# Optimization experiments

Measured on AMD Instinct MI355X. Metric: run time of the kernel, lower is better.

## Reference

```python
"""Hybrid decoder block: one sandwich-normalised mixer sub-layer with two parallel
causal token-mixer branches (Griffin RG-LRU recurrence and Diff-Transformer
differential attention, NoPE). Both branches carry a Mamba-style SiLU gate
path, are projected to D_MODEL, merged by per-channel sigmoid gates computed
from the normalised input, then sent through one output projection.

Inputs:  x (BATCH, SEQ, D_MODEL) float32 plus per-layer parameters stacked on a
         leading DEPTH axis.
Output:  (BATCH, SEQ, D_MODEL)
"""
import math
import jax, jax.numpy as jnp
from jax import lax
import numpy as np

D_MODEL = 1024
BATCH = 8
SEQ = 4096
DEPTH = 1

D_RNN = D_MODEL
RNN_BLOCKS = 16
RNN_BLOCK = D_RNN // RNN_BLOCKS
CONV_WIDTH = 4
LRU_C = 8.0
N_HEADS = 8
HEAD_DIM = D_MODEL // (2 * N_HEADS)
V_DIM = 2 * HEAD_DIM
D_QK = N_HEADS * 2 * HEAD_DIM
D_ATTN = N_HEADS * V_DIM
Q_BLOCK = 128
SPLIT_SIZES = (D_RNN, D_RNN, D_QK, D_QK, D_ATTN, D_ATTN, 2 * D_MODEL)
D_IN_TOTAL = sum(SPLIT_SIZES)
NORM_EPS = 1e-6


def lambda_init(layer_idx):
    return 0.8 - 0.6 * math.exp(-0.3 * layer_idx)


def rmsnorm(x, g):
    xf = x.astype(jnp.float32)
    y = xf * lax.rsqrt(jnp.mean(xf * xf, axis=-1, keepdims=True) + NORM_EPS)
    return (y * g.astype(jnp.float32)).astype(x.dtype)


def causal_depthwise_conv(x, w, b):
    S = x.shape[1]
    xp = jnp.pad(x, ((0, 0), (CONV_WIDTH - 1, 0), (0, 0)))
    y = xp[:, 0:S] * w[0]
    for tap in range(1, CONV_WIDTH):
        y = y + xp[:, tap:tap + S] * w[tap]
    return y + b


def rg_lru(x, wa, ba, wx, bx, a_param):
    B, S, _ = x.shape
    xf = x.astype(jnp.float32)
    xb = xf.reshape(B, S, RNN_BLOCKS, RNN_BLOCK)
    r = jax.nn.sigmoid(jnp.einsum('bsgi,gij->bsgj', xb, wa.astype(jnp.float32)) + ba).reshape(B, S, D_RNN)
    i = jax.nn.sigmoid(jnp.einsum('bsgi,gij->bsgj', xb, wx.astype(jnp.float32)) + bx).reshape(B, S, D_RNN)
    log_a = -LRU_C * r * jax.nn.softplus(-a_param.astype(jnp.float32))
    a = jnp.exp(log_a)
    b = jnp.sqrt(-jnp.expm1(2.0 * log_a)) * (i * xf)

    def combine(left, right):
        a1, b1 = left
        a2, b2 = right
        return a1 * a2, a2 * b1 + b2

    _, h = lax.associative_scan(combine, (a, b), axis=1)
    return h.astype(x.dtype)


def diff_attention(q, k, v, lam):
    S = q.shape[1]
    scale = HEAD_DIM ** -0.5
    outs = []
    for qb in range(S // Q_BLOCK):
        q0 = qb * Q_BLOCK
        q1 = q0 + Q_BLOCK
        s = jnp.einsum('bqhcd,bkhcd->bhcqk', q[:, q0:q1], k[:, :q1]).astype(jnp.float32) * scale
        mask = (q0 + jnp.arange(Q_BLOCK))[:, None] >= jnp.arange(q1)[None, :]
        s = jnp.where(mask, s, -jnp.inf)
        p = jax.nn.softmax(s, axis=-1)
        w = p[:, :, 0] - lam * p[:, :, 1]
        outs.append(jnp.einsum('bhqk,bkhe->bqhe', w.astype(v.dtype), v[:, :q1]))
    return jnp.concatenate(outs, axis=1)


def setup_inputs(seed: int = 0) -> dict:
    key = jax.random.key(seed)
    ks = jax.random.split(key, 24)
    f32 = jnp.float32
    nrm = lambda k, shape, s: jax.random.normal(k, shape, f32) * s
    x = jax.random.normal(ks[0], (BATCH, SEQ, D_MODEL), f32)
    pre_g = 1.0 + nrm(ks[1], (DEPTH, D_MODEL), 0.02)
    post_g = 1.0 + nrm(ks[2], (DEPTH, D_MODEL), 0.02)
    w_in = nrm(ks[3], (DEPTH, D_MODEL, D_IN_TOTAL), D_MODEL ** -0.5)
    conv_w = nrm(ks[4], (DEPTH, CONV_WIDTH, D_RNN), CONV_WIDTH ** -0.5)
    conv_b = nrm(ks[5], (DEPTH, D_RNN), 0.01)
    lru_wa = nrm(ks[6], (DEPTH, RNN_BLOCKS, RNN_BLOCK, RNN_BLOCK), RNN_BLOCK ** -0.5)
    lru_ba = nrm(ks[7], (DEPTH, RNN_BLOCKS, RNN_BLOCK), 0.01)
    lru_wx = nrm(ks[8], (DEPTH, RNN_BLOCKS, RNN_BLOCK, RNN_BLOCK), RNN_BLOCK ** -0.5)
    lru_bx = nrm(ks[9], (DEPTH, RNN_BLOCKS, RNN_BLOCK), 0.01)
    r0 = jax.random.uniform(ks[10], (DEPTH, D_RNN), f32, 0.9, 0.999)
    s0 = r0 ** (1.0 / LRU_C)
    lru_a = jnp.log(s0) - jnp.log1p(-s0)
    attn_lq1 = nrm(ks[11], (DEPTH, HEAD_DIM), 0.1)
    attn_lk1 = nrm(ks[12], (DEPTH, HEAD_DIM), 0.1)
    attn_lq2 = nrm(ks[13], (DEPTH, HEAD_DIM), 0.1)
    attn_lk2 = nrm(ks[14], (DEPTH, HEAD_DIM), 0.1)
    subln_g = 1.0 + nrm(ks[15], (DEPTH, V_DIM), 0.02)
    w_br_rnn = nrm(ks[16], (DEPTH, D_RNN, D_MODEL), D_RNN ** -0.5)
    w_br_attn = nrm(ks[17], (DEPTH, D_ATTN, D_MODEL), D_ATTN ** -0.5)
    w_out = nrm(ks[18], (DEPTH, D_MODEL, D_MODEL), D_MODEL ** -0.5)
    return {"x": x, "pre_g": pre_g, "post_g": post_g, "w_in": w_in,
            "conv_w": conv_w, "conv_b": conv_b, "lru_wa": lru_wa, "lru_ba": lru_ba,
            "lru_wx": lru_wx, "lru_bx": lru_bx, "lru_a": lru_a,
            "attn_lq1": attn_lq1, "attn_lk1": attn_lk1, "attn_lq2": attn_lq2,
            "attn_lk2": attn_lk2, "subln_g": subln_g, "w_br_rnn": w_br_rnn,
            "w_br_attn": w_br_attn, "w_out": w_out}


def reference(x, pre_g, post_g, w_in, conv_w, conv_b, lru_wa, lru_ba, lru_wx, lru_bx,
              lru_a, attn_lq1, attn_lk1, attn_lq2, attn_lk2, subln_g, w_br_rnn,
              w_br_attn, w_out):
    B, S, _ = x.shape
    split_points = [int(v) for v in np.cumsum(SPLIT_SIZES)[:-1]]
    h = x
    for l in range(DEPTH):
        u = rmsnorm(h, pre_g[l])
        z = jnp.einsum('bsd,df->bsf', u, w_in[l])
        xr, zr, q, k, v, za, gm = jnp.split(z, split_points, axis=-1)

        xc = causal_depthwise_conv(xr, conv_w[l], conv_b[l])
        y_r = rg_lru(xc, lru_wa[l], lru_ba[l], lru_wx[l], lru_bx[l], lru_a[l]) * jax.nn.silu(zr)

        lam_init = lambda_init(l)
        lam = (jnp.exp(jnp.sum(attn_lq1[l] * attn_lk1[l]).astype(jnp.float32))
               - jnp.exp(jnp.sum(attn_lq2[l] * attn_lk2[l]).astype(jnp.float32)) + lam_init)
        qh = q.reshape(B, S, N_HEADS, 2, HEAD_DIM)
        kh = k.reshape(B, S, N_HEADS, 2, HEAD_DIM)
        vh = v.reshape(B, S, N_HEADS, V_DIM)
        o = diff_attention(qh, kh, vh, lam)
        o = rmsnorm(o, subln_g[l]) * (1.0 - lam_init)
        y_a = o.reshape(B, S, D_ATTN) * jax.nn.silu(za)

        g_r, g_a = jnp.split(jax.nn.sigmoid(gm), 2, axis=-1)
        m = (g_r * jnp.einsum('bse,ed->bsd', y_r, w_br_rnn[l])
             + g_a * jnp.einsum('bse,ed->bsd', y_a, w_br_attn[l]))
        y = jnp.einsum('bsd,de->bse', m, w_out[l])
        h = h + rmsnorm(y, post_g[l])
    return h
```

## Files before the change

### kernel.hip

```cpp
#include <hip/hip_runtime.h>
#include <hip/hip_cooperative_groups.h>
#include <cstdio>
#include <cstdint>
__device__ __forceinline__ int lane_id_() { return (int)__builtin_amdgcn_mbcnt_hi(~0u, __builtin_amdgcn_mbcnt_lo(~0u, 0u)); }
namespace pg8 {
#define PG8_LAS __attribute__((address_space(3)))
typedef unsigned short bf16_t;
typedef short bf16x8 __attribute__((ext_vector_type(8)));
typedef float f32x4 __attribute__((ext_vector_type(4)));
typedef unsigned u32x4 __attribute__((ext_vector_type(4)));
constexpr int BM = 256, BK = 64, HALF = 128, HTB = HALF * BK * 2  , STAGE_BYTES = 8 * HTB, NXCD = 8, WGM = 8;

__host__ __device__ __forceinline__ int lds_byte(int r, int c) { const int st = (r >> 4) * 2 + (c >> 5), rr = r & 15, cc = c & 31, ob = rr * 64 + cc * 2; return st * 1024 + (ob ^ (((ob >> 9) & 1) << 5)); }
__host__ __device__ __forceinline__ void stage_rc(int b, int& R, int& C) { const int st = b / 1024, sb = b % 1024, swz = sb ^ (((sb >> 9) & 1) << 5); R = (st >> 1) * 16 + swz / 64; C = (st & 1) * 32 + (swz % 64) / 2; }
__host__ __device__ __forceinline__ int perm32(int rho) { const int n = rho >> 4, i = rho & 15; return 8 * (i >> 2) + 4 * n + (i & 3); }

struct Unit { int pm, pn; };
struct Gemm { const bf16_t* A; const bf16_t* Bt; int M, N, K; };

struct StaticOrder {
    int nM, nN, nwg, G, c;
    __host__ __device__ void init(int M, int N, int G_, int c_) { nM = M / BM; nN = N / BM; nwg = nM * nN; G = G_; c = c_; }
    __host__ __device__ bool next(int i, Unit& u) const {
        const long L = (long)i * G + c; if (L >= nwg) return false;
        int wgid = (int)L; { const int q = nwg / NXCD, r = nwg % NXCD, xcd = wgid % NXCD, off = wgid / NXCD; wgid = (xcd < r ? xcd * (q + 1) : r * (q + 1) + (xcd - r) * q) + off; }
        const int nig = WGM * nN, gid = wgid / nig, fm = gid * WGM, gsz = (nM - fm) < WGM ? (nM - fm) : WGM;
        u.pm = fm + ((wgid % nig) % gsz); u.pn = (wgid % nig) / gsz; return true;
    }
    __device__ __forceinline__ void a_ready(const Unit&) const {}
    __device__ __forceinline__ void done(const Unit&) const {}
};

__device__ __forceinline__ unsigned cvt_pk_bf16(float lo, float hi) { unsigned r; asm volatile("v_cvt_pk_bf16_f32 %0, %1, %2" : "=v"(r) : "v"(lo), "v"(hi)); return r; }
typedef float f32x2 __attribute__((ext_vector_type(2)));
__device__ __forceinline__ float bf_lo(unsigned w) { return __builtin_bit_cast(float, w << 16); }
__device__ __forceinline__ float bf_hi(unsigned w) { return __builtin_bit_cast(float, w & 0xffff0000u); }
__device__ __forceinline__ float sigmoid_f(float v) { return __builtin_amdgcn_rcpf(1.0f + __builtin_amdgcn_exp2f(-1.4426950408889634f * v)); }
struct EpiSplit {
    static constexpr bool PERM = true, AFTER_DRAIN = false;
    bf16_t* O; size_t split_stride; unsigned acts; float scl;
    __device__ __forceinline__ void operator()(const f32x4 (&acc)[2][2][4][2], const Unit& u, int wr, int wc, int fr, int fq) const {
        const int row0 = u.pm * BM + wr * 64 + fr; int colt = u.pn * BM; const int t = colt >> 10; bf16_t* base = O + (size_t)t * split_stride; colt -= t << 10;
        const int act = (int)((acts >> (4 * t)) & 15u);
        const int col0 = colt + wc * 32 + 8 * fq;
#pragma unroll
        for (int ai = 0; ai < 2; ++ai)
#pragma unroll
            for (int m = 0; m < 4; ++m) { bf16_t* rowp = base + (size_t)(row0 + ai * HALF + m * 16) * 1024 + col0;
#pragma unroll
                for (int bj = 0; bj < 2; ++bj) { f32x4 v0 = acc[ai][bj][m][0], v1 = acc[ai][bj][m][1];
                    if (act == 1) {
#pragma unroll
                        for (int e = 0; e < 4; ++e) { v0[e] = v0[e] * sigmoid_f(v0[e]); v1[e] = v1[e] * sigmoid_f(v1[e]); }
                    } else if (act == 2) {
#pragma unroll
                        for (int e = 0; e < 4; ++e) { v0[e] = sigmoid_f(v0[e]); v1[e] = sigmoid_f(v1[e]); }
                    } else if (act == 3) { v0 = v0 * scl; v1 = v1 * scl; }
                    u32x4 w; w.x = cvt_pk_bf16(v0[0], v0[1]); w.y = cvt_pk_bf16(v0[2], v0[3]); w.z = cvt_pk_bf16(v1[0], v1[1]); w.w = cvt_pk_bf16(v1[2], v1[3]);
                    *(u32x4*)(rowp + bj * HALF) = w; } }
    }
};
template <bool ACCUM> struct EpiGate {
    static constexpr bool PERM = true, AFTER_DRAIN = false;
    const bf16_t* G; bf16_t* Mb;
    __device__ __forceinline__ void operator()(const f32x4 (&acc)[2][2][4][2], const Unit& u, int wr, int wc, int fr, int fq) const {
        const int row0 = u.pm * BM + wr * 64 + fr, col0 = u.pn * BM + wc * 32 + 8 * fq;
#pragma unroll
        for (int ai = 0; ai < 2; ++ai)
#pragma unroll
            for (int m = 0; m < 4; ++m) { const size_t off = (size_t)(row0 + ai * HALF + m * 16) * 1024 + col0;
#pragma unroll
                for (int bj = 0; bj < 2; ++bj) { const f32x4 a0 = acc[ai][bj][m][0], a1 = acc[ai][bj][m][1];
                    const u32x4 g = *(const u32x4*)(G + off + bj * HALF);
                    f32x4 v0, v1;
                    v0[0] = bf_lo(g.x) * a0[0]; v0[1] = bf_hi(g.x) * a0[1]; v0[2] = bf_lo(g.y) * a0[2]; v0[3] = bf_hi(g.y) * a0[3];
                    v1[0] = bf_lo(g.z) * a1[0]; v1[1] = bf_hi(g.z) * a1[1]; v1[2] = bf_lo(g.w) * a1[2]; v1[3] = bf_hi(g.w) * a1[3];
                    if (ACCUM) { const u32x4 o = *(const u32x4*)(Mb + off + bj * HALF);
                        v0[0] += bf_lo(o.x); v0[1] += bf_hi(o.x); v0[2] += bf_lo(o.y); v0[3] += bf_hi(o.y);
                        v1[0] += bf_lo(o.z); v1[1] += bf_hi(o.z); v1[2] += bf_lo(o.w); v1[3] += bf_hi(o.w); }
                    u32x4 w; w.x = cvt_pk_bf16(v0[0], v0[1]); w.y = cvt_pk_bf16(v0[2], v0[3]); w.z = cvt_pk_bf16(v1[0], v1[1]); w.w = cvt_pk_bf16(v1[2], v1[3]);
                    *(u32x4*)(Mb + off + bj * HALF) = w; } }
    }
};
struct EpiF32Stats {
    static constexpr bool PERM = false, AFTER_DRAIN = false;
    float* Y; float* stats;
    __device__ __forceinline__ void operator()(const f32x4 (&acc)[2][2][4][2], const Unit& u, int wr, int wc, int fr, int fq) const {
        const int col0 = u.pn * BM + wc * 32 + 4 * fq;
#pragma unroll
        for (int ai = 0; ai < 2; ++ai)
#pragma unroll
            for (int m = 0; m < 4; ++m) { const int r = u.pm * BM + ai * HALF + wr * 64 + m * 16 + fr; const size_t off = (size_t)r * 1024 + col0; float s = 0.f;
#pragma unroll
                for (int bj = 0; bj < 2; ++bj)
#pragma unroll
                    for (int n = 0; n < 2; ++n) { const f32x4 x = acc[ai][bj][m][n]; *(f32x4*)(Y + off + bj * HALF + n * 16) = x; s += (x[0] * x[0] + x[1] * x[1]) + (x[2] * x[2] + x[3] * x[3]); }
                s += __shfl_xor(s, 16); s += __shfl_xor(s, 32);
                if (fq == 0) stats[(size_t)r * 16 + u.pn * 4 + wc] = s; }
    }
};
template <class Epi, class Sched, bool ALIGN_EPI = false, bool SP2 = false>
__device__ __forceinline__ void gemm_phase(PG8_LAS unsigned char* lds, const Gemm g, const Sched& S, const Epi& E, const int wave_) {
    const int lane = lane_id_(), wid = wave_, tid = wid * 64 + lane, wr = wid >> 2, wc = wid & 3, fr = lane & 15, fq = lane >> 4;
    const int K = g.K, nt = K / BK;
    unsigned voffA[2], voffB[2];
#pragma unroll
    for (int i = 0; i < 2; ++i) { int R, C; stage_rc(tid * 16 + i * 8192, R, C); const int Rb = Epi::PERM ? ((R & ~31) + perm32(R & 31)) : R;
        voffA[i] = (unsigned)(R * K + C) * 2u; voffB[i] = (unsigned)(Rb * K + C) * 2u; }
    const size_t kstep = (size_t)(BK * 2);
    const size_t hstep = (size_t)HALF * K * 2;
    const size_t tstep = 2 * hstep;
    const unsigned ldsw = (unsigned)wid * 1024u;
    const int aoff = lds_byte(wr * 64 + fr, fq * 8), boff = lds_byte(wc * 32 + fr, fq * 8);
#define PG8_SA(b, h) (((b) * 2 + (h)) * HTB)
#define PG8_SB(b, h) ((4 + (b) * 2 + (h)) * HTB)
#define PG8_STAGE(bufoff, gbase, voff) do { _Pragma("unroll") for (int _i = 0; _i < 2; ++_i) \
        __builtin_amdgcn_global_load_lds((const unsigned*)((const char*)(gbase) + (voff)[_i]), (PG8_LAS unsigned*)(lds + (bufoff) + ldsw + _i * 8192), 16, 0, 0); } while (0)
#define PG8_LDA(dst, b, h) do { _Pragma("unroll") for (int m = 0; m < 4; ++m) _Pragma("unroll") for (int k = 0; k < 2; ++k) dst[m][k] = *(const PG8_LAS bf16x8*)(lds + PG8_SA(b, h) + aoff + m * 2048 + k * 1024); } while (0)
#define PG8_LDB(dst, b, h) do { _Pragma("unroll") for (int n = 0; n < 2; ++n) _Pragma("unroll") for (int k = 0; k < 2; ++k) dst[n][k] = *(const PG8_LAS bf16x8*)(lds + PG8_SB(b, h) + boff + n * 2048 + k * 1024); } while (0)
#define PG8_MMA(ai, bj, At, Bt) do { __builtin_amdgcn_s_setprio(1); _Pragma("unroll") for (int m = 0; m < 4; ++m) _Pragma("unroll") for (int n = 0; n < 2; ++n) _Pragma("unroll") for (int k = 0; k < 2; ++k) \
        acc[ai][bj][m][n] = __builtin_amdgcn_mfma_f32_16x16x32_bf16(Bt[n][k], At[m][k], acc[ai][bj][m][n], 0, 0, 0); __builtin_amdgcn_s_setprio(0); } while (0)
#define PG8_WAIT_V(n) asm volatile("s_waitcnt vmcnt(" #n ")" ::: "memory")
#define PG8_WAIT_L(n) asm volatile("s_waitcnt lgkmcnt(" #n ")" ::: "memory")
#define PG8_BAR __builtin_amdgcn_s_barrier()
#define PG8_SCHED __builtin_amdgcn_sched_barrier(0)
    Unit cur, nxt; int ui = 0;
    if (!S.next(0, cur)) return;
    f32x4 acc[2][2][4][2];
#pragma unroll
    for (int a = 0; a < 2; ++a)
#pragma unroll
        for (int b = 0; b < 2; ++b)
#pragma unroll
            for (int m = 0; m < 4; ++m)
#pragma unroll
                for (int n = 0; n < 2; ++n) acc[a][b][m][n] = (f32x4){0.f, 0.f, 0.f, 0.f};
    bf16x8 At[4][2], B0[2][2], B1[2][2];
    const char* cA = (const char*)g.A + (size_t)cur.pm * tstep; const char* cB = (const char*)g.Bt + (size_t)cur.pn * tstep;
    S.a_ready(cur);
    if constexpr (SP2) {
        PG8_STAGE(PG8_SB(0, 0), cB, voffB); PG8_STAGE(PG8_SB(0, 1), cB + hstep, voffB); PG8_STAGE(PG8_SA(0, 0), cA, voffA); PG8_STAGE(PG8_SA(0, 1), cA + hstep, voffA);
        if (wr == 1) PG8_BAR;
        PG8_WAIT_V(2); PG8_BAR;
        PG8_STAGE(PG8_SB(1, 0), cB + kstep, voffB); PG8_STAGE(PG8_SA(1, 0), cA + kstep, voffA); PG8_STAGE(PG8_SB(1, 1), cB + hstep + kstep, voffB);
        PG8_WAIT_V(6); PG8_BAR;
    } else {
        PG8_STAGE(PG8_SB(0, 0), cB, voffB); PG8_STAGE(PG8_SA(0, 0), cA, voffA); PG8_STAGE(PG8_SB(0, 1), cB + hstep, voffB); PG8_STAGE(PG8_SA(0, 1), cA + hstep, voffA);
        if (wr == 1) PG8_BAR;
        PG8_WAIT_V(4); PG8_BAR;
        PG8_STAGE(PG8_SB(1, 0), cB + kstep, voffB); PG8_STAGE(PG8_SA(1, 0), cA + kstep, voffA); PG8_STAGE(PG8_SB(1, 1), cB + hstep + kstep, voffB);
        PG8_WAIT_V(6); PG8_BAR;
    }
    for (;;) {
        const bool has_next = S.next(ui + 1, nxt);
        const char* nA = has_next ? (const char*)g.A + (size_t)nxt.pm * tstep : cA; const char* nB = has_next ? (const char*)g.Bt + (size_t)nxt.pn * tstep : cB;
        for (int t = 0; t < nt; t += 2) {
            const bool last = (t == nt - 2);
            const char* a1 = cA + (size_t)(t + 1) * kstep;
            const char* a2 = last ? nA : cA + (size_t)(t + 2) * kstep; const char* b2 = last ? nB : cB + (size_t)(t + 2) * kstep;
            const char* a3 = a2 + kstep; const char* b3 = b2 + kstep;
            if (last && has_next) S.a_ready(nxt);
            if constexpr (SP2) {
            PG8_LDB(B0, 0, 0); PG8_LDB(B1, 0, 1); PG8_SCHED; PG8_LDA(At, 0, 0); PG8_STAGE(PG8_SA(1, 1), a1 + hstep, voffA);
            PG8_WAIT_V(8); PG8_WAIT_L(0); PG8_BAR; PG8_MMA(0, 0, At, B0); PG8_MMA(0, 1, At, B1); PG8_BAR; PG8_SCHED;
            PG8_LDA(At, 0, 1); PG8_STAGE(PG8_SB(0, 0), b2, voffB); PG8_STAGE(PG8_SB(0, 1), b2 + hstep, voffB); PG8_STAGE(PG8_SA(0, 0), a2, voffA);
            PG8_WAIT_V(8); PG8_WAIT_L(0); PG8_BAR; PG8_MMA(1, 0, At, B0); PG8_MMA(1, 1, At, B1); PG8_BAR; PG8_SCHED;
            PG8_LDB(B0, 1, 0); PG8_LDB(B1, 1, 1); PG8_SCHED; PG8_LDA(At, 1, 0); PG8_STAGE(PG8_SA(0, 1), a2 + hstep, voffA);
            PG8_WAIT_V(8); PG8_WAIT_L(0); PG8_BAR; PG8_MMA(0, 0, At, B0); PG8_MMA(0, 1, At, B1); PG8_BAR; PG8_SCHED;
            PG8_LDA(At, 1, 1); PG8_STAGE(PG8_SB(1, 0), b3, voffB); PG8_STAGE(PG8_SB(1, 1), b3 + hstep, voffB); PG8_STAGE(PG8_SA(1, 0), a3, voffA);
            PG8_WAIT_V(8); PG8_WAIT_L(0); PG8_BAR; PG8_MMA(1, 0, At, B0); PG8_MMA(1, 1, At, B1); PG8_BAR; PG8_SCHED;
            } else {
            PG8_LDB(B0, 0, 0); PG8_SCHED; PG8_LDA(At, 0, 0); PG8_STAGE(PG8_SA(1, 1), a1 + hstep, voffA);
            PG8_WAIT_L(8); PG8_BAR; PG8_WAIT_L(0); PG8_MMA(0, 0, At, B0); PG8_BAR; PG8_SCHED;
            PG8_LDB(B1, 0, 1); PG8_STAGE(PG8_SB(0, 0), b2, voffB);
            PG8_BAR; PG8_WAIT_L(0); PG8_MMA(0, 1, At, B1); PG8_BAR;
            PG8_LDA(At, 0, 1); PG8_STAGE(PG8_SA(0, 0), a2, voffA);
            PG8_BAR; PG8_WAIT_L(0); PG8_MMA(1, 0, At, B0); PG8_BAR; PG8_SCHED;
            PG8_STAGE(PG8_SB(0, 1), b2 + hstep, voffB);
            PG8_WAIT_V(6); PG8_BAR; PG8_MMA(1, 1, At, B1); PG8_BAR;
            PG8_LDB(B0, 1, 0); PG8_SCHED; PG8_LDA(At, 1, 0); PG8_STAGE(PG8_SA(0, 1), a2 + hstep, voffA);
            PG8_WAIT_L(8); PG8_BAR; PG8_WAIT_L(0); PG8_MMA(0, 0, At, B0); PG8_BAR; PG8_SCHED;
            PG8_LDB(B1, 1, 1); PG8_STAGE(PG8_SB(1, 0), b3, voffB);
            PG8_BAR; PG8_WAIT_L(0); PG8_MMA(0, 1, At, B1); PG8_BAR;
            PG8_LDA(At, 1, 1); PG8_STAGE(PG8_SA(1, 0), a3, voffA);
            PG8_BAR; PG8_WAIT_L(0); PG8_MMA(1, 0, At, B0); PG8_BAR; PG8_SCHED;
            PG8_STAGE(PG8_SB(1, 1), b3 + hstep, voffB);
            PG8_WAIT_V(6); PG8_BAR; PG8_MMA(1, 1, At, B1); PG8_BAR;
            }
        }
        if constexpr (ALIGN_EPI) { if (wr == 0) PG8_BAR; }
        if constexpr (!Epi::AFTER_DRAIN) { E(acc, cur, wr, wc, fr, fq); S.done(cur); }
        if (!has_next) break;
#pragma unroll
        for (int a = 0; a < 2; ++a)
#pragma unroll
            for (int b = 0; b < 2; ++b)
#pragma unroll
                for (int m = 0; m < 4; ++m)
#pragma unroll
                    for (int n = 0; n < 2; ++n) acc[a][b][m][n] = (f32x4){0.f, 0.f, 0.f, 0.f};
        cur = nxt; cA = nA; cB = nB; ++ui;
        if constexpr (ALIGN_EPI) { if (wr == 1) PG8_BAR; }
    }
    PG8_WAIT_V(0);
    if constexpr (!ALIGN_EPI) { if (wr == 0) PG8_BAR; }
    PG8_BAR;
    if constexpr (Epi::AFTER_DRAIN) { E.fused(acc, cur, wr, wc, fr, fq, lds, wid, lane); S.done(cur); }
#undef PG8_SA
#undef PG8_SB
#undef PG8_STAGE
#undef PG8_LDA
#undef PG8_LDB
#undef PG8_MMA
#undef PG8_WAIT_V
#undef PG8_WAIT_L
#undef PG8_BAR
#undef PG8_SCHED
}
}

#ifndef PG8_SP2
#define PG8_SP2 true
#endif
#ifndef PG8_ALIGN
#define PG8_ALIGN true
#endif
#include <hip/hip_bf16.h>
#include <cmath>
#include <hip/hip_bf16.h>
#include <cmath>
namespace attn_body {
using bf16=__hip_bfloat16;
using bf16x8=__attribute__((ext_vector_type(8)))short;
using s16x4=__attribute__((ext_vector_type(4)))short;
using f32x16=__attribute__((ext_vector_type(16)))float;
using u32x4=__attribute__((ext_vector_type(4)))unsigned;
constexpr int BATCH=8,NHEAD=16,SEQ=4096,D=64,DM=NHEAD*D,OPITCH=2048;
constexpr int NW=8,QBLK=32,QB=QBLK*NW,KVBLK=64,NQB=SEQ/QB;
constexpr int ATTN_PITCH=DM, ATTN_UNIT_ROWS=QB;
__device__ __forceinline__ int crow(int r,int hi){return (r&3)+8*(r>>2)+4*hi;}
#define SBAR() __builtin_amdgcn_sched_barrier(0)
__device__ __forceinline__ void cmask(f32x16&p0,f32x16&p1,int jb,int qrel,int hi){
  const float NEG=-INFINITY; int kb=64*jb+4*hi;
  #pragma unroll
  for(int r=0;r<16;++r){int kv=kb+(r&3)+8*(r>>2); if(kv>qrel)p0[r]=NEG; if(kv+32>qrel)p1[r]=NEG;}
}

constexpr int NSLOT=3, SLOTB=8192;
constexpr int LDS_K=0, LDS_V=NSLOT*SLOTB, LDS_WS=2*NSLOT*SLOTB, LDS_OST=LDS_WS+NW*64*4, LDS_BYTES=LDS_OST+NW*4096;
constexpr float C2=0.125f*1.4426950408889634f;
__device__ __forceinline__ void glds16(const void*gsrc,unsigned lds_dst){unsigned keep;
  asm volatile("s_mov_b32 %0, m0\n\ts_mov_b32 m0, %2\n\ts_nop 0\n\tglobal_load_lds_dwordx4 %1, off\n\ts_mov_b32 m0, %0":"=&s"(keep):"v"(gsrc),"s"(lds_dst):"memory");}
__device__ __forceinline__ float max3f(float a,float b,float c){float r;asm("v_max3_f32 %0, %1, %2, %3":"=v"(r):"v"(a),"v"(b),"v"(c));return r;}
__device__ __forceinline__ float max2f(float a,float b){float r;asm("v_max_f32_e32 %0, %1, %2":"=v"(r):"v"(a),"v"(b));return r;}
__device__ __forceinline__ float fadd_s(float a,float b){float r;asm("v_add_f32_e32 %0, %1, %2":"=v"(r):"v"(a),"v"(b));return r;}
__device__ __forceinline__ float fsub_s(float a,float b){float r;asm("v_sub_f32_e32 %0, %1, %2":"=v"(r):"v"(a),"v"(b));return r;}
typedef float f32x2_t __attribute__((ext_vector_type(2))); typedef __bf16 bf16x2_t __attribute__((ext_vector_type(2)));
__device__ __forceinline__ unsigned cvtpk_s(float lo,float hi){f32x2_t v={lo,hi};bf16x2_t b=__builtin_convertvector(v,bf16x2_t);return __builtin_bit_cast(unsigned,b);}
#define WAIT_BAR(N) asm volatile("s_waitcnt vmcnt(" #N ") lgkmcnt(0)\n\ts_barrier":::"memory")

__device__ __forceinline__ void qkt(f32x16&p0,f32x16&p1,const char*Kslot,const bf16x8*qr,const f32x16&negm,int r32,int hi){
  const char*kb=Kslot+hi*1024+r32*16;
  #pragma unroll
  for(int d0=0;d0<4;++d0){
    const bf16x8 b0=*reinterpret_cast<const bf16x8*>(kb+d0*2048);
    const bf16x8 b1=*reinterpret_cast<const bf16x8*>(kb+d0*2048+512);
    if(d0==0){p0=__builtin_amdgcn_mfma_f32_32x32x16_bf16(b0,qr[0],negm,0,0,0);p1=__builtin_amdgcn_mfma_f32_32x32x16_bf16(b1,qr[0],negm,0,0,0);}
    else{p0=__builtin_amdgcn_mfma_f32_32x32x16_bf16(b0,qr[d0],p0,0,0,0);p1=__builtin_amdgcn_mfma_f32_32x32x16_bf16(b1,qr[d0],p1,0,0,0);}}
}
typedef __attribute__((address_space(3))) const char* lds_cptr;
typedef short v4i16_t __attribute__((ext_vector_type(4)));
__device__ __forceinline__ void kload8(bf16x8*kf,lds_cptr kp){
  kf[0]=*(const __attribute__((address_space(3))) bf16x8*)(kp);      kf[1]=*(const __attribute__((address_space(3))) bf16x8*)(kp+512);
  kf[2]=*(const __attribute__((address_space(3))) bf16x8*)(kp+2048); kf[3]=*(const __attribute__((address_space(3))) bf16x8*)(kp+2560);
  kf[4]=*(const __attribute__((address_space(3))) bf16x8*)(kp+4096); kf[5]=*(const __attribute__((address_space(3))) bf16x8*)(kp+4608);
  kf[6]=*(const __attribute__((address_space(3))) bf16x8*)(kp+6144); kf[7]=*(const __attribute__((address_space(3))) bf16x8*)(kp+6656);
}
__device__ __forceinline__ void kload2(bf16x8*kf,lds_cptr kp,int j){ kf[2*j]=*(const __attribute__((address_space(3))) bf16x8*)(kp+j*2048); kf[2*j+1]=*(const __attribute__((address_space(3))) bf16x8*)(kp+j*2048+512); }
__device__ __forceinline__ s16x4 vtr(lds_cptr p){ return __builtin_bit_cast(s16x4,__builtin_amdgcn_ds_read_tr16_b64_v4i16((__attribute__((address_space(3))) v4i16_t*)p)); }
__device__ __forceinline__ float rowmax(const f32x16&p0,const f32x16&p1){
  float a=max3f(p0[0],p0[1],p1[0]),b=max3f(p0[2],p0[3],p1[1]);a=max3f(a,p1[2],p1[3]);
  #pragma unroll
  for(int r=4;r<16;r+=4){a=max3f(a,p0[r],p0[r+1]);b=max3f(b,p0[r+2],p0[r+3]);a=max3f(a,p1[r],p1[r+1]);b=max3f(b,p1[r+2],p1[r+3]);}
  const float m=max2f(a,b);
  auto rr=__builtin_amdgcn_permlane32_swap(__float_as_uint(m),__float_as_uint(m),false,false);
  return max2f(__uint_as_float(rr[0]),__uint_as_float(rr[1]));
}
__device__ __forceinline__ void pv(f32x16*o,int vb,bf16x8 pa0,bf16x8 pa1,bf16x8 pa2,bf16x8 pa3){
  #pragma unroll
  for(int d0=0;d0<2;++d0){s16x4 lo[4],hi[4];
    #pragma unroll
    for(int ks=0;ks<4;++ks){
      asm volatile("ds_read_b64_tr_b16 %0,%1 offset:%c2":"=&v"(lo[ks]):"v"(vb),"i"(d0*4096+ks*1024):"memory");
      asm volatile("ds_read_b64_tr_b16 %0,%1 offset:%c2":"=&v"(hi[ks]):"v"(vb),"i"(d0*4096+ks*1024+512):"memory");}
    asm volatile("s_waitcnt lgkmcnt(0)":::"memory");SBAR();
    #define PK(k) (bf16x8){lo[k][0],lo[k][1],lo[k][2],lo[k][3],hi[k][0],hi[k][1],hi[k][2],hi[k][3]}
    o[d0]=__builtin_amdgcn_mfma_f32_32x32x16_bf16(pa0,PK(0),o[d0],0,0,0);
    o[d0]=__builtin_amdgcn_mfma_f32_32x32x16_bf16(pa1,PK(1),o[d0],0,0,0);
    o[d0]=__builtin_amdgcn_mfma_f32_32x32x16_bf16(pa2,PK(2),o[d0],0,0,0);
    o[d0]=__builtin_amdgcn_mfma_f32_32x32x16_bf16(pa3,PK(3),o[d0],0,0,0);
    #undef PK
  }
}

#ifndef ATTN_STORE16
#define ATTN_STORE16(p,v) (*(u32x4*)(p)=(v))
#endif
template<int THRL> __device__ __forceinline__ void attn_unit(int b,int h,int vh,int qb,const bf16*Q,const bf16*__restrict__ K,const bf16*__restrict__ V,bf16*O,char*shm,const int wave_){
  const int lane=lane_id_(),r32=lane&31,hi=lane>>5; const int wid=wave_; const int tid=wid*64+lane;
  const long rowbase=(long)b*SEQ; const int q0=qb*QB;
  const bf16*Qw=Q+(rowbase+q0+wid*QBLK)*DM+h*D;
  const bf16*Kh=K+rowbase*DM+h*D,*Vh=V+rowbase*DM+(h>>1)*128+vh*64;
  const unsigned lds0=(unsigned)(uintptr_t)shm;
  float*wsf=(float*)(shm+LDS_WS)+wid*64;
  const bf16*ksrc=Kh+(long)lane*DM+wid*8;
  const bf16*vsrc=Vh+(long)(16*(wid&3)+(lane>>2))*DM+(wid>>2)*32+(lane&3)*8;
  const unsigned kdst=lds0+LDS_K+wid*1024, vdst=lds0+LDS_V+wid*1024;
  #define DMA_K(t,slot) glds16(ksrc+(long)(t)*KVBLK*DM,(unsigned)__builtin_amdgcn_readfirstlane(kdst+(slot)))
  #define DMA_V(t,slot) glds16(vsrc+(long)(t)*KVBLK*DM,(unsigned)__builtin_amdgcn_readfirstlane(vdst+(slot)))
  const char*Kbase=shm+LDS_K; bf16x8 kf[8];
  const lds_cptr shm3=(lds_cptr)shm; const lds_cptr kp0=shm3+LDS_K+hi*1024+r32*16; const lds_cptr vp0=shm3+LDS_V+((lane>>4)&1)*32+(lane&3)*8+(4*hi+((lane&15)>>2))*64;
  const int NT=(q0+QB)/KVBLK;
  DMA_K(0,0);DMA_V(0,0);DMA_K(1,SLOTB);
  bf16x8 qr[4];
  #pragma unroll
  for(int d0=0;d0<4;++d0)qr[d0]=*reinterpret_cast<const bf16x8*>(&Qw[(long)r32*DM+d0*16+hi*8]);
  float mhat=0.f,l_reg=0.f;f32x16 o[2];o[0]=f32x16{};o[1]=f32x16{};f32x16 negm=f32x16{};asm volatile("":"+v"(negm));
  const int qrel=wid*QBLK+r32;
  #define CMASK(P0,P1,t) do{int jb_=(t)-(NT-4); if(jb_>=0)cmask(P0,P1,jb_,qrel,hi);}while(0)
  bool resc=false;
  #define START(P0,P1) do{ const float rm=rowmax(P0,P1); resc=false; \
    { const float dl=rm; mhat=fadd_s(mhat,dl); \
      _Pragma("unroll") for(int r=0;r<16;++r){P0[r]=fsub_s(P0[r],dl);P1[r]=fsub_s(P1[r],dl);} \
      _Pragma("unroll") for(int r=0;r<16;++r)negm[r]=-mhat; asm volatile("":"+v"(negm)); } \
    _Pragma("unroll") for(int r=0;r<16;++r)P0[r]=__builtin_amdgcn_exp2f(P0[r]); }while(0)
  #define RESC() do{ if(resc){ asm volatile("s_waitcnt lgkmcnt(0)":::"memory"); \
      _Pragma("unroll") for(int d_=0;d_<2;++d_) _Pragma("unroll") for(int r=0;r<16;++r)o[d_][r]*=wsf[crow(r,hi)]; } }while(0)
  f32x16 pA0,pA1,pB0,pB1;
  int sl_prev=0,sl_cur=0,sl_next=SLOTB;
  #define ROT() do{sl_prev=sl_cur;sl_cur=sl_next;sl_next=(sl_next==(NSLOT-1)*SLOTB)?0:sl_next+SLOTB;}while(0)
  DMA_K(2,2*SLOTB);
  WAIT_BAR(3);
  qkt(pA0,pA1,Kbase,qr,negm,r32,hi);asm volatile("s_nop 15\n\ts_nop 7":"+v"(pA0),"+v"(pA1));CMASK(pA0,pA1,0);
  START(pA0,pA1);
  _Pragma("unroll") for(int r=0;r<16;++r)pA1[r]=__builtin_amdgcn_exp2f(pA1[r]);
  WAIT_BAR(0);
  DMA_K(3,0);DMA_V(1,SLOTB);
  ROT();
  kload8(kf,kp0+sl_cur);
  WAIT_BAR(2);
  s16x4 vlo[8],vhi[8]; u32x4 pw0,pw1,pw2,pw3;
  #define PKW(P,B) cvtpk_s(P[B],P[B+1])
  #define PAF(k) __builtin_bit_cast(bf16x8,pw##k)
  #define VFR(i) (bf16x8){vlo[i][0],vlo[i][1],vlo[i][2],vlo[i][3],vhi[i][0],vhi[i][1],vhi[i][2],vhi[i][3]}
  #define PIN(x) asm volatile("":"+v"(x))
  #define MX3(a,b,c) __builtin_fmaxf(__builtin_fmaxf((a),(b)),(c))
  #define GAPA(MF,A0,A1,A2,A3,W0,W1,PW) do{ MF; sacc+=A0; sacc+=A1; sacc+=A2; sacc+=A3; PIN(sacc); W0; W1; PIN(PW); SBAR(); }while(0)
  #define EX(v) __builtin_amdgcn_exp2f(v)
  #define GAPB(MF,X,B) do{ MF; X[B]=EX(X[B]); X[B+1]=EX(X[B+1]); X[B+2]=EX(X[B+2]); X[B+3]=EX(X[B+3]); PIN(X); SBAR(); }while(0)
  #define VRD(i) do{ vlo[i]=vtr(vp_+(((i)>>2)*4096+((i)&3)*1024)); vhi[i]=vtr(vp_+(((i)>>2)*4096+((i)&3)*1024+512)); }while(0)
  #define KRD(G,j) do{ if(G){ kload2(kf,kp0+sl_next,j); SBAR(); } }while(0)
  #define STEP(C0,C1,P0,P1,t,GK,GV,GL) do{ SBAR(); \
    const lds_cptr vp_=vp0+sl_prev; \
    VRD(0); SBAR(); float sacc=(P0[0]+P0[1]); \
    GAPA(C0=__builtin_amdgcn_mfma_f32_32x32x16_bf16(kf[0],qr[0],negm,0,0,0), P0[2],P0[3],P0[4],P0[5],     pw0[0]=PKW(P0,0), pw0[1]=PKW(P0,2), pw0); \
    GAPA(C1=__builtin_amdgcn_mfma_f32_32x32x16_bf16(kf[1],qr[0],negm,0,0,0), P0[6],P0[7],P0[8],P0[9],     pw0[2]=PKW(P0,4), pw0[3]=PKW(P0,6), pw0); \
    VRD(4); SBAR(); GAPA(C0=__builtin_amdgcn_mfma_f32_32x32x16_bf16(kf[2],qr[1],C0,0,0,0),   P0[10],P0[11],P0[12],P0[13], pw1[0]=PKW(P0,8), pw1[1]=PKW(P0,10), pw1); \
    GAPA(C1=__builtin_amdgcn_mfma_f32_32x32x16_bf16(kf[3],qr[1],C1,0,0,0),   P0[14],P0[15],P1[0],P1[1],   pw1[2]=PKW(P0,12),pw1[3]=PKW(P0,14), pw1); \
    VRD(1); SBAR(); GAPA(C0=__builtin_amdgcn_mfma_f32_32x32x16_bf16(kf[4],qr[2],C0,0,0,0),   P1[2],P1[3],P1[4],P1[5],     pw2[0]=PKW(P1,0), pw2[1]=PKW(P1,2), pw2); \
    GAPA(C1=__builtin_amdgcn_mfma_f32_32x32x16_bf16(kf[5],qr[2],C1,0,0,0),   P1[6],P1[7],P1[8],P1[9],     pw2[2]=PKW(P1,4), pw2[3]=PKW(P1,6), pw2); \
    VRD(5); SBAR(); GAPA(C0=__builtin_amdgcn_mfma_f32_32x32x16_bf16(kf[6],qr[3],C0,0,0,0),   P1[10],P1[11],P1[12],P1[13], pw3[0]=PKW(P1,8), pw3[1]=PKW(P1,10), pw3); \
    GAPA(C1=__builtin_amdgcn_mfma_f32_32x32x16_bf16(kf[7],qr[3],C1,0,0,0),   P1[14],P1[15],0.f,0.f,       pw3[2]=PKW(P1,12),pw3[3]=PKW(P1,14), pw3); \
    l_reg+=sacc; \
    if(GK){DMA_K((t)+3,sl_cur);} if(GV){DMA_V((t)+1,sl_next);} \
    CMASK(C0,C1,t); \
    { float a=MX3(C0[0],C0[1],C1[0]),b=MX3(C0[2],C0[3],C1[1]); a=MX3(a,C1[2],C1[3]); \
      _Pragma("unroll") for(int r=4;r<16;r+=4){a=MX3(a,C0[r],C0[r+1]);b=MX3(b,C0[r+2],C0[r+3]);a=MX3(a,C1[r],C1[r+1]);b=MX3(b,C1[r+2],C1[r+3]);} \
      float rm=__builtin_fmaxf(a,b); { auto rr=__builtin_amdgcn_permlane32_swap(__float_as_uint(rm),__float_as_uint(rm),false,false); rm=__builtin_fmaxf(__uint_as_float(rr[0]),__uint_as_float(rr[1])); } \
      resc=false; \
      if(__builtin_expect(__any(rm>(float)THRL),0)){ const float dl=__builtin_fmaxf(rm,0.f); mhat+=dl; \
        _Pragma("unroll") for(int r=0;r<16;++r){C0[r]-=dl;C1[r]-=dl;} \
        _Pragma("unroll") for(int r=0;r<16;++r)negm[r]=-mhat; asm volatile("":"+v"(negm)); \
        const float f=__builtin_amdgcn_exp2f(-dl); l_reg*=f; { int l2_=lane_id_(); asm volatile("":"+v"(l2_)); if(l2_<32)((float*)(shm+LDS_WS))[wid*64+l2_]=f; } resc=true; } } \
    SBAR(); \
    VRD(2); SBAR(); GAPB(o[0]=__builtin_amdgcn_mfma_f32_32x32x16_bf16(PAF(0),VFR(0),o[0],0,0,0), C0,0); \
    VRD(6); SBAR(); GAPB(o[1]=__builtin_amdgcn_mfma_f32_32x32x16_bf16(PAF(0),VFR(4),o[1],0,0,0), C0,4); \
    VRD(3); SBAR(); KRD(GL,0); GAPB(o[0]=__builtin_amdgcn_mfma_f32_32x32x16_bf16(PAF(1),VFR(1),o[0],0,0,0), C0,8); \
    VRD(7); SBAR(); KRD(GL,1); GAPB(o[1]=__builtin_amdgcn_mfma_f32_32x32x16_bf16(PAF(1),VFR(5),o[1],0,0,0), C0,12); \
    KRD(GL,2); GAPB(o[0]=__builtin_amdgcn_mfma_f32_32x32x16_bf16(PAF(2),VFR(2),o[0],0,0,0), C1,0); \
    KRD(GL,3); GAPB(o[1]=__builtin_amdgcn_mfma_f32_32x32x16_bf16(PAF(2),VFR(6),o[1],0,0,0), C1,4); \
    GAPB(o[0]=__builtin_amdgcn_mfma_f32_32x32x16_bf16(PAF(3),VFR(3),o[0],0,0,0), C1,8); \
    GAPB(o[1]=__builtin_amdgcn_mfma_f32_32x32x16_bf16(PAF(3),VFR(7),o[1],0,0,0), C1,12); \
    }while(0)
  int t=1;
  #undef CMASK
  #define CMASK(P0,P1,t) do{}while(0)
  for(;t+5<NT;t+=2){
    STEP(pB0,pB1,pA0,pA1,t,true,true,true);     WAIT_BAR(2); RESC(); ROT();
    STEP(pA0,pA1,pB0,pB1,t+1,true,true,true);   WAIT_BAR(2); RESC(); ROT();
  }
  #undef CMASK
  #define CMASK(P0,P1,t) do{int jb_=(t)-(NT-4); if(jb_>=0)cmask(P0,P1,jb_,qrel,hi);}while(0)
  #define ENDW(tt) do{ if((tt)+3<NT){WAIT_BAR(2);} else if((tt)+2<NT){WAIT_BAR(1);} else {WAIT_BAR(0);} }while(0)
  for(;t+1<NT;t+=2){
    STEP(pB0,pB1,pA0,pA1,t,(t+3<NT),(t+1<NT),(t+1<NT));       ENDW(t);   RESC(); ROT();
    STEP(pA0,pA1,pB0,pB1,t+1,(t+4<NT),(t+2<NT),(t+2<NT));     ENDW(t+1); RESC(); ROT();
  }
  STEP(pB0,pB1,pA0,pA1,NT-1,false,false,false); RESC();
  { float sacc=pB0[0]+pB0[1]; _Pragma("unroll") for(int r=2;r<16;++r)sacc+=pB0[r]; _Pragma("unroll") for(int r=0;r<16;++r)sacc+=pB1[r]; l_reg+=sacc;
    pw0=(u32x4){PKW(pB0,0),PKW(pB0,2),PKW(pB0,4),PKW(pB0,6)};pw1=(u32x4){PKW(pB0,8),PKW(pB0,10),PKW(pB0,12),PKW(pB0,14)};pw2=(u32x4){PKW(pB1,0),PKW(pB1,2),PKW(pB1,4),PKW(pB1,6)};pw3=(u32x4){PKW(pB1,8),PKW(pB1,10),PKW(pB1,12),PKW(pB1,14)};
    SBAR(); pv(o,(int)(unsigned long)(vp0+sl_cur),PAF(0),PAF(1),PAF(2),PAF(3)); }
  #undef PKW
  #undef PAF
  #undef VFR
  #undef PIN
  #undef MX3
  #undef GAPA
  #undef GAPB
  #undef EX
  #undef VRD
  #undef KRD
  #undef STEP
  #undef ENDW
  {auto rr=__builtin_amdgcn_permlane32_swap(__float_as_uint(l_reg),__float_as_uint(l_reg),false,false);l_reg=__uint_as_float(rr[0])+__uint_as_float(rr[1]);}
  if(hi==0)wsf[32+r32]=l_reg;asm volatile("s_waitcnt lgkmcnt(0)":::"memory");
  float rli[16];
  #pragma unroll
  for(int r=0;r<16;++r)rli[r]=__builtin_amdgcn_rcpf(wsf[32+crow(r,hi)]);
  bf16*Ow=O+(rowbase+q0+wid*QBLK)*OPITCH+h*128+vh*64;
  { bf16*stg=(bf16*)(shm+LDS_OST)+wid*2048;
    #pragma unroll
    for(int r=0;r<16;++r){const int orow=crow(r,hi);
      #pragma unroll
      for(int d0=0;d0<2;++d0)stg[orow*64+d0*32+r32]=__float2bfloat16(o[d0][r]*rli[r]);}
    asm volatile("s_waitcnt lgkmcnt(0)":::"memory");
    #pragma unroll
    for(int i=0;i<4;++i){const int row=i*8+(lane>>3),ch=lane&7; const u32x4 v=*(const u32x4*)(stg+row*64+ch*8); ATTN_STORE16(Ow+(long)row*OPITCH+ch*8,v);} }
  asm volatile("s_waitcnt lgkmcnt(0)\n\ts_barrier":::"memory");
  #undef DMA_K
  #undef DMA_V
  #undef CMASK
  #undef START
  #undef RESC
  #undef ROT
}
constexpr int ATTN_LDS_BYTES=LDS_BYTES;
struct AttnTensors { const bf16* Q; const bf16* K; const bf16* V; bf16* O; };
struct AttnUnit { int bh; int vh; int qb; };
struct StaticOrder {
  int vcu, G;
  __device__ __forceinline__ explicit StaticOrder(int vcu_,int G_):vcu(vcu_),G(G_){}
  __device__ __forceinline__ bool next(int i,AttnUnit&u)const{ const int s=vcu+(i>>4)*G; if(s>=BATCH*NHEAD*2)return false; u.bh=s>>1; u.vh=s&1; const int j=i&15; u.qb=(j&1)?(j>>1):(NQB-1-(j>>1)); return true; }
};
template<class Sched,int THRL=8> __device__ __forceinline__ void attn_phase(char*lds,const AttnTensors&T,const Sched&S,const int wave_){
  AttnUnit u;
  for(int i=0;S.next(i,u);++i){ attn_unit<THRL>(u.bh/NHEAD,u.bh%NHEAD,u.vh,u.qb,T.Q,T.K,T.V,T.O,lds,wave_); }
}
#undef SBAR
#undef WAIT_BAR
}
#define GAS __attribute__((address_space(1)))
#define LAS __attribute__((address_space(3)))
#define XB_TMO      128
#define XB_XCNT(j)  (256  + 64 * (j))
#define XB_XSUB(j)  (1280 + 64 * (j))
#define XB_XGEN(j)  (2304 + 64 * (j))
#define XB_TOP      3328
#define XB_TOPGEN   3392
#define XCD_BAR_WORDS 3456
#define XB_SPIN_CAP (1u << 18)

__device__ __forceinline__ unsigned xb_ld(unsigned* p)              { return __hip_atomic_load(p, __ATOMIC_RELAXED, __HIP_MEMORY_SCOPE_AGENT); }
__device__ __forceinline__ unsigned xb_add(unsigned* p, unsigned v) { return __hip_atomic_fetch_add(p, v, __ATOMIC_RELAXED, __HIP_MEMORY_SCOPE_AGENT); }
__device__ __forceinline__ unsigned xb_xcc_id() { return (unsigned)__builtin_amdgcn_s_getreg((3 << 11) | 20) & 0xFu; }
#define XB_SPIN(cond, bar) do { unsigned _sp = 0; while (cond) { __builtin_amdgcn_s_sleep(1); \
    if ((++_sp & 255u) == 0u) { if (xb_ld(&(bar)[XB_TMO])) break; if (_sp > XB_SPIN_CAP) { atomicAdd(&(bar)[XB_TMO], 1u); break; } } } } while (0)

struct XcdBarrier {
    unsigned* bar; unsigned x;
    volatile LAS unsigned* st;
};

__device__ __forceinline__ XcdBarrier xcd_barrier_post(unsigned* bar, volatile LAS unsigned* st, const bool lane0w0) {
    XcdBarrier b; b.bar = bar; b.x = xb_xcc_id(); b.st = st;
    if (lane0w0) (void)xb_add(&bar[XB_XCNT(b.x)], 1u);
    return b;
}
__device__ __forceinline__ void xcd_barrier_complete(unsigned* bar, unsigned x, unsigned& nloc, unsigned& nx) {
    const unsigned G = gridDim.x * gridDim.y * gridDim.z;
    unsigned sum, cnt, mine, sp = 0u;
    for (;;) {
        sum = 0u; cnt = 0u; mine = 0u;
#pragma unroll
        for (unsigned j = 0; j < 16; ++j) { const unsigned c = xb_ld(&bar[XB_XCNT(j)]); sum += c; cnt += (c > 0u) ? 1u : 0u; mine = (j == x) ? c : mine; }
        if (sum == G) break;
        __builtin_amdgcn_s_sleep(1);
        if ((++sp & 255u) == 0u) { if (xb_ld(&bar[XB_TMO])) break; if (sp > XB_SPIN_CAP) { atomicAdd(&bar[XB_TMO], 1u); break; } }
    }
    nloc = mine > 0u ? mine : 1u; nx = cnt > 0u ? cnt : 1u;
}

__device__ __forceinline__ void xcd_barrier(const XcdBarrier& b, const bool lane0w0) {
    asm volatile("s_waitcnt vmcnt(0)" ::: "memory");
    __syncthreads();
    if (lane0w0) {
        unsigned* bar = b.bar;
        __builtin_amdgcn_s_waitcnt(0);
        unsigned nloc = b.st[0], nx = b.st[1];
        if (nloc == 0u) { xcd_barrier_complete(bar, b.x, nloc, nx); b.st[0] = nloc; b.st[1] = nx; }
        const unsigned old = xb_add(&bar[XB_XSUB(b.x)], 1u);
        const unsigned gen = old / nloc;
        if (old + 1u == (gen + 1u) * nloc) {
            __builtin_amdgcn_fence(__ATOMIC_RELEASE, "agent");
            asm volatile("s_waitcnt vmcnt(0)" ::: "memory");
            const unsigned og = xb_add(&bar[XB_TOP], 1u);
            const unsigned tg = og / nx;
            if (og + 1u == (tg + 1u) * nx) xb_add(&bar[XB_TOPGEN], 1u);
            else XB_SPIN(xb_ld(&bar[XB_TOPGEN]) == tg, bar);
            __builtin_amdgcn_fence(__ATOMIC_ACQUIRE, "agent");
            xb_add(&bar[XB_XGEN(b.x)], 1u);
            asm volatile("s_waitcnt vmcnt(0)" ::: "memory");
        } else {
            XB_SPIN(xb_ld(&bar[XB_XGEN(b.x)]) == gen, bar);
            __builtin_amdgcn_fence(__ATOMIC_ACQUIRE, "agent");
            asm volatile("s_waitcnt vmcnt(0)" ::: "memory");
        }
    }
    __syncthreads();
}
namespace cg = cooperative_groups;
constexpr int NWAVES = 8;
constexpr int BATCH = 8, SEQ = 4096, D = 1024, M = BATCH * SEQ, NIN = 8192;
constexpr float NORM_EPS = 1e-6f;
constexpr float LAM_INIT = 0.2f;
constexpr size_t MiB = 1u << 20, SLOT = 64 * MiB;
constexpr size_t WS_XR = 0 * SLOT, WS_ZR = 1 * SLOT  , WS_Q = 2 * SLOT  , WS_K = 3 * SLOT  , WS_V = 4 * SLOT  , WS_ZA = 5 * SLOT  , WS_U = 6 * SLOT;
constexpr size_t WS_MISC = 7 * SLOT;
constexpr size_t WS_CTL = WS_MISC, CTL_ZERO_BYTES = 64 * 1024;
constexpr size_t WS_CARRY = WS_MISC + 1 * MiB;
constexpr size_t WS_STATS = WS_MISC + 2 * MiB;
constexpr size_t WS_WIN = WS_MISC + 4 * MiB;
constexpr size_t WS_WR = WS_MISC + 20 * MiB, WS_WA = WS_MISC + 22 * MiB, WS_WO = WS_MISC + 24 * MiB, WS_END = WS_MISC + 26 * MiB;
constexpr int LDS_BYTES = 147456;
constexpr int MISC_OFF = 131072 + 320;

typedef unsigned short bf16;
typedef unsigned v4u __attribute__((ext_vector_type(4)));
typedef float f32x4 __attribute__((ext_vector_type(4)));
typedef float f32x16 __attribute__((ext_vector_type(16)));
typedef short bf16x8 __attribute__((ext_vector_type(8)));
#define LDS_WAIT() asm volatile("s_waitcnt lgkmcnt(0)" ::: "memory")
__device__ __forceinline__ unsigned f2bf(float f) { unsigned u = __builtin_bit_cast(unsigned, f); return (u + 0x7fffu + ((u >> 16) & 1u)) >> 16; }
typedef float f32x2_ __attribute__((ext_vector_type(2))); typedef __bf16 bf16x2_ __attribute__((ext_vector_type(2)));
__device__ __forceinline__ unsigned pk2(float lo, float hi) { f32x2_ v = {lo, hi}; return __builtin_bit_cast(unsigned, __builtin_convertvector(v, bf16x2_)); }
__device__ __forceinline__ float bflo(unsigned w) { return __builtin_bit_cast(float, w << 16); }
__device__ __forceinline__ float bfhi(unsigned w) { return __builtin_bit_cast(float, w & 0xffff0000u); }
__device__ __forceinline__ float sigm(float v) { return __builtin_amdgcn_rcpf(1.0f + __builtin_amdgcn_exp2f(-1.4426950408889634f * v)); }
__device__ __forceinline__ float wave_sum(float v) {
#pragma unroll
    for (int o = 1; o < 64; o <<= 1) v += __shfl_xor(v, o);
    return v;
}

struct Frame {
    LAS unsigned char* lds;
    int wave, vcu, G;
    const float* in[19]; float* out; unsigned char* ws;
};
enum { I_X = 0, I_PREG, I_POSTG, I_WIN, I_CONVW, I_CONVB, I_WA, I_BA, I_WX, I_BX, I_LRUA, I_LQ1, I_LK1, I_LQ2, I_LK2, I_SUBG, I_WBR, I_WBA, I_WOUT };

__device__ __forceinline__ void p0_transpose_item(const float* W, int K, int N, bf16* WT, LAS float* scr, int item, int lane) {
    const int nblk = N / 32, kb = item / nblk, nb = item % nblk, k0 = 64 * kb, n0 = 32 * nb;
#pragma unroll 8
    for (int i = 0; i < 32; ++i) { const int kk = 2 * i + (lane >> 5); scr[kk * 33 + (lane & 31)] = W[(size_t)(k0 + kk) * N + n0 + (lane & 31)]; }
    LDS_WAIT(); asm volatile("" ::: "memory");
    const int c = lane & 7;
#pragma unroll
    for (int j = 0; j < 4; ++j) { const int n = (lane >> 3) + 8 * j; const LAS float* s = scr + (8 * c) * 33 + n;
        v4u o; o.x = pk2(s[0 * 33], s[1 * 33]); o.y = pk2(s[2 * 33], s[3 * 33]); o.z = pk2(s[4 * 33], s[5 * 33]); o.w = pk2(s[6 * 33], s[7 * 33]);
        *(GAS v4u*)(WT + (size_t)(n0 + n) * K + k0 + 8 * c) = o; }
    LDS_WAIT(); asm volatile("" ::: "memory");
}
__device__ __forceinline__ void p0_prologue(Frame& F) {
    LAS float* scr = (LAS float*)(F.lds + F.wave * 16384);
    const int gw = F.vcu * NWAVES + F.wave, NGW = F.G * NWAVES;
    constexpr int I_BIG = (D / 64) * (NIN / 32), I_SM = (D / 64) * (D / 32);
    constexpr int NITEMS = I_BIG + 3 * I_SM;
    for (int it = gw; it < NITEMS; it += NGW) {
        int r = it;
        if (r < I_BIG) { p0_transpose_item(F.in[I_WIN], D, NIN, (bf16*)(F.ws + WS_WIN), scr, r, lane_id_()); continue; } r -= I_BIG;
        if (r < I_SM) { p0_transpose_item(F.in[I_WBR], D, D, (bf16*)(F.ws + WS_WR), scr, r, lane_id_()); continue; } r -= I_SM;
        if (r < I_SM) { p0_transpose_item(F.in[I_WBA], D, D, (bf16*)(F.ws + WS_WA), scr, r, lane_id_()); continue; } r -= I_SM;
        p0_transpose_item(F.in[I_WOUT], D, D, (bf16*)(F.ws + WS_WO), scr, r, lane_id_());
    }
    const GAS f32x4* gp = (const GAS f32x4*)F.in[I_PREG] + lane_id_();
    f32x4 gg[4];
#pragma unroll
    for (int j = 0; j < 4; ++j) gg[j] = gp[64 * j];
    for (int m = gw; m < M; m += NGW) {
        const GAS f32x4* xr = (const GAS f32x4*)(F.in[I_X] + (size_t)m * D) + lane_id_();
        f32x4 v[4]; float s = 0.f;
#pragma unroll
        for (int j = 0; j < 4; ++j) { v[j] = xr[64 * j]; s += (v[j].x * v[j].x + v[j].y * v[j].y) + (v[j].z * v[j].z + v[j].w * v[j].w); }
        const float rstd = 1.0f / sqrtf(wave_sum(s) * (1.f / D) + NORM_EPS);
        GAS unsigned long long* o8 = (GAS unsigned long long*)((bf16*)(F.ws + WS_U) + (size_t)m * D) + lane_id_();
#pragma unroll
        for (int j = 0; j < 4; ++j) { const f32x4 y = v[j] * rstd * gg[j]; o8[64 * j] = (unsigned long long)pk2(y.x, y.y) | ((unsigned long long)pk2(y.z, y.w) << 32); }
    }
}

constexpr int SC_WFRAG = 0;
constexpr int SC_CONV = 16384;
constexpr int SC_WAVE = 16384 + 2048, SC_WAVE_BYTES = 5120 + 4608;
__device__ __forceinline__ int crow16(int r, int hi) { return (r & 3) + 8 * (r >> 2) + 4 * hi; }
template <bool PASS2> __device__ __forceinline__ void scan_phase(Frame& F) {
    const int lane = lane_id_(), tid_ = F.wave * 64 + lane, r32 = lane & 31, hi = lane >> 5;
    LAS unsigned char* const lw = F.lds + SC_WAVE + F.wave * SC_WAVE_BYTES;
    LAS unsigned char* const lz = lw + 5120;
    const LAS float* const lc = (const LAS float*)(F.lds + SC_CONV);
    const bf16* XR = (const bf16*)(F.ws + WS_XR); bf16* ZR = (bf16*)(F.ws + WS_ZR);
    float* carry = (float*)(F.ws + WS_CARRY);
    for (int wi = F.vcu; wi < BATCH * 16 * 2; wi += F.G) {
        const int b = wi >> 5, g = (wi >> 1) & 15, half = wi & 1, sc = half * 8 + F.wave, c0 = g * 64;
        __syncthreads();
        for (int idx = tid_; idx < 1024; idx += NWAVES * 64) {
            const int mat = idx >> 9, f = (idx >> 6) & 7, kk = f >> 1, nt = f & 1, ln = idx & 63, n = 32 * nt + (ln & 31), kb = 16 * kk + 8 * (ln >> 5);
            const float* W = F.in[mat ? I_WX : I_WA] + (size_t)(g * 64 + kb) * 64 + n;
            v4u o; o.x = pk2(W[0], W[64]); o.y = pk2(W[128], W[192]); o.z = pk2(W[256], W[320]); o.w = pk2(W[384], W[448]);
            *(LAS v4u*)(F.lds + SC_WFRAG + idx * 16) = o;
        }
        if (tid_ < 320) { const int tap = tid_ >> 6, ch = tid_ & 63; ((LAS float*)(F.lds + SC_CONV))[tid_] = (tap < 4) ? F.in[I_CONVW][tap * D + c0 + ch] : F.in[I_CONVB][c0 + ch]; }
        __syncthreads();
        float cba[2], cbx[2], ckc[2], H[2], P[2];
#pragma unroll
        for (int nt = 0; nt < 2; ++nt) { const int c = c0 + 32 * nt + r32; cba[nt] = F.in[I_BA][c]; cbx[nt] = F.in[I_BX][c];
            ckc[nt] = -8.0f * 1.4426950408889634f * log1pf(expf(-F.in[I_LRUA][c])); H[nt] = 0.f; P[nt] = 1.f; }
        if (PASS2) {
            for (int j0 = 0; j0 < sc; j0 += 8) {
                float2 ab[8][2];
#pragma unroll
                for (int jj = 0; jj < 8; ++jj)
#pragma unroll
                    for (int nt = 0; nt < 2; ++nt) ab[jj][nt] = *(const float2*)(carry + ((size_t)(b * 16 + ((j0 + jj) & 15)) * D + c0 + 32 * nt + r32) * 2);
#pragma unroll
                for (int jj = 0; jj < 8; ++jj) if (j0 + jj < sc) {
#pragma unroll
                    for (int nt = 0; nt < 2; ++nt) H[nt] = ab[jj][nt].x * H[nt] + ab[jj][nt].y; }
            }
        }
        bf16x8 idf[4];
#pragma unroll
        for (int kk = 0; kk < 4; ++kk) { const int d = (32 * (kk >> 1) + r32) - (16 * kk + 8 * hi); v4u w;
            w.x = (d == 0 ? 0x3F80u : 0u) | (d == 1 ? 0x3F800000u : 0u); w.y = (d == 2 ? 0x3F80u : 0u) | (d == 3 ? 0x3F800000u : 0u);
            w.z = (d == 4 ? 0x3F80u : 0u) | (d == 5 ? 0x3F800000u : 0u); w.w = (d == 6 ? 0x3F80u : 0u) | (d == 7 ? 0x3F800000u : 0u);
            idf[kk] = __builtin_bit_cast(bf16x8, w); }
        v4u nx[5], nz[4];
#define SC_LOAD(T0) do { _Pragma("unroll") for (int i = 0; i < 5; ++i) { const int row = i * 8 + (lane >> 3), ch = lane & 7, t = (T0) - 3 + row; \
                nx[i] = (v4u){0u, 0u, 0u, 0u}; if (row < 35 && t >= 0) nx[i] = *(const GAS v4u*)(XR + (size_t)(b * SEQ + t) * D + c0 + ch * 8); } \
            if (PASS2) { _Pragma("unroll") for (int i = 0; i < 4; ++i) { const int row = i * 8 + (lane >> 3), ch = lane & 7; \
                nz[i] = *(const GAS v4u*)(ZR + (size_t)(b * SEQ + (T0) + row) * D + c0 + ch * 8); } } } while (0)
        SC_LOAD(sc * 256);
        for (int sub = 0; sub < 8; ++sub) {
            const int t0 = sc * 256 + sub * 32;
#pragma unroll
            for (int i = 0; i < 5; ++i) { const int row = i * 8 + (lane >> 3), ch = lane & 7; if (row < 35) *(LAS v4u*)(lw + row * 144 + ch * 16) = nx[i]; }
            if (PASS2) {
#pragma unroll
                for (int i = 0; i < 4; ++i) { const int row = i * 8 + (lane >> 3), ch = lane & 7; *(LAS v4u*)(lz + row * 144 + ch * 16) = nz[i]; }
            }
            if (sub < 7) SC_LOAD(t0 + 32);
            bf16x8 af[4];
#pragma unroll
            for (int kk = 0; kk < 4; ++kk) { const int cb = 16 * kk + 8 * hi;
                f32x4 a0 = *(const LAS f32x4*)(lc + 256 + cb), a1 = *(const LAS f32x4*)(lc + 256 + cb + 4);
#pragma unroll
                for (int tap = 0; tap < 4; ++tap) { const v4u x = *(const LAS v4u*)(lw + (r32 + tap) * 144 + cb * 2);
                    const f32x4 w0 = *(const LAS f32x4*)(lc + tap * 64 + cb), w1 = *(const LAS f32x4*)(lc + tap * 64 + cb + 4);
                    a0[0] += w0[0] * bflo(x.x); a0[1] += w0[1] * bfhi(x.x); a0[2] += w0[2] * bflo(x.y); a0[3] += w0[3] * bfhi(x.y);
                    a1[0] += w1[0] * bflo(x.z); a1[1] += w1[1] * bfhi(x.z); a1[2] += w1[2] * bflo(x.w); a1[3] += w1[3] * bfhi(x.w); }
                v4u w; w.x = pk2(a0[0], a0[1]); w.y = pk2(a0[2], a0[3]); w.z = pk2(a1[0], a1[1]); w.w = pk2(a1[2], a1[3]);
                af[kk] = __builtin_bit_cast(bf16x8, w); }
#pragma unroll
            for (int nt = 0; nt < 2; ++nt) {
                f32x16 accR = {}, accI = {}, accX = {};
#pragma unroll
                for (int kk = 0; kk < 4; ++kk) {
                    const bf16x8 fa = *(const LAS bf16x8*)(F.lds + SC_WFRAG + ((0 * 8 + kk * 2 + nt) * 64 + lane) * 16);
                    const bf16x8 fx = *(const LAS bf16x8*)(F.lds + SC_WFRAG + ((1 * 8 + kk * 2 + nt) * 64 + lane) * 16);
                    accR = __builtin_amdgcn_mfma_f32_32x32x16_bf16(af[kk], fa, accR, 0, 0, 0);
                    accI = __builtin_amdgcn_mfma_f32_32x32x16_bf16(af[kk], fx, accI, 0, 0, 0);
                    if ((kk >> 1) == nt) accX = __builtin_amdgcn_mfma_f32_32x32x16_bf16(af[kk], idf[kk], accX, 0, 0, 0);
                }
                float Ap[16], hl[16], Aq[4], Bq[4];
#pragma unroll
                for (int q = 0; q < 4; ++q) { float pa = 1.f, hh = 0.f;
#pragma unroll
                    for (int j = 0; j < 4; ++j) { const int r = 4 * q + j;
                        const float rg = sigm(accR[r] + cba[nt]), ig = sigm(accI[r] + cbx[nt]);
                        const float a = __builtin_amdgcn_exp2f(ckc[nt] * rg);
                        const float bb = __builtin_amdgcn_sqrtf(fmaxf(1.0f - a * a, 0.f)) * ig * accX[r];
                        hh = a * hh + bb; pa *= a; Ap[r] = pa; hl[r] = hh; }
                    Aq[q] = pa; Bq[q] = hh; }
                float Ao[4], Bo[4];
#pragma unroll
                for (int q = 0; q < 4; ++q) { Ao[q] = __shfl_xor(Aq[q], 32); Bo[q] = __shfl_xor(Bq[q], 32); }
                float ci[4]; float Hc = H[nt], Pc = P[nt]; const bool up = (hi != 0);
#pragma unroll
                for (int q = 0; q < 4; ++q) { const float a0 = up ? Ao[q] : Aq[q], b0 = up ? Bo[q] : Bq[q], a1 = up ? Aq[q] : Ao[q], b1 = up ? Bq[q] : Bo[q];
                    const float mid = a0 * Hc + b0; ci[q] = up ? mid : Hc; Hc = a1 * mid + b1; Pc *= a0 * a1; }
                H[nt] = Hc; P[nt] = Pc;
                if (PASS2) {
#pragma unroll
                    for (int q = 0; q < 4; ++q) {
#pragma unroll
                        for (int j = 0; j < 4; ++j) { const int r = 4 * q + j; const float hv = Ap[r] * ci[q] + hl[r];
                            LAS unsigned short* zp = (LAS unsigned short*)(lz + crow16(r, hi) * 144 + (32 * nt + r32) * 2);
                            const float zs = __builtin_bit_cast(float, (unsigned)(*zp) << 16);
                            *zp = (unsigned short)pk2(hv * zs, 0.f); } }
                }
            }
            if (PASS2) {
#pragma unroll
                for (int i = 0; i < 4; ++i) { const int row = i * 8 + (lane >> 3), ch = lane & 7;
                    *(GAS v4u*)(ZR + (size_t)(b * SEQ + t0 + row) * D + c0 + ch * 8) = *(const LAS v4u*)(lz + row * 144 + ch * 16); }
            }
        }
#undef SC_LOAD
        if (!PASS2) { if (hi == 0) {
#pragma unroll
            for (int nt = 0; nt < 2; ++nt) *(float2*)(carry + ((size_t)(b * 16 + sc) * D + c0 + 32 * nt + r32) * 2) = make_float2(P[nt], H[nt]); } }
    }
    __syncthreads();
}

__device__ __forceinline__ void combine_phase(Frame& F) {
    const int gw = F.vcu * NWAVES + F.wave, NGW = F.G * NWAVES, lane = lane_id_(), hd = lane >> 3, p = lane & 7;
    const float l1 = wave_sum(F.in[I_LQ1][lane] * F.in[I_LK1][lane]), l2 = wave_sum(F.in[I_LQ2][lane] * F.in[I_LK2][lane]);
    const float lam = expf(l1) - expf(l2) + LAM_INIT;
    float gsc[16];
#pragma unroll
    for (int i = 0; i < 16; ++i) gsc[i] = F.in[I_SUBG][p * 16 + i] * (1.0f - LAM_INIT);
    const bf16* OB = (const bf16*)F.out; bf16* ZA = (bf16*)(F.ws + WS_ZA);
    for (int m = gw; m < M; m += NGW) {
        const bf16* ob = OB + (size_t)m * 2048 + hd * 256 + p * 16;
        const v4u a0 = *(const GAS v4u*)ob, a1 = *(const GAS v4u*)(ob + 8), b0 = *(const GAS v4u*)(ob + 128), b1 = *(const GAS v4u*)(ob + 136);
        bf16* zp = ZA + (size_t)m * D + hd * 128 + p * 16;
        const v4u z0 = *(const GAS v4u*)zp, z1 = *(const GAS v4u*)(zp + 8);
        float o[16]; const unsigned aw[8] = {a0.x, a0.y, a0.z, a0.w, a1.x, a1.y, a1.z, a1.w}, bw[8] = {b0.x, b0.y, b0.z, b0.w, b1.x, b1.y, b1.z, b1.w}, zw[8] = {z0.x, z0.y, z0.z, z0.w, z1.x, z1.y, z1.z, z1.w};
        float ss = 0.f;
#pragma unroll
        for (int i = 0; i < 8; ++i) { o[2 * i] = bflo(aw[i]) - lam * bflo(bw[i]); o[2 * i + 1] = bfhi(aw[i]) - lam * bfhi(bw[i]); ss += o[2 * i] * o[2 * i] + o[2 * i + 1] * o[2 * i + 1]; }
        ss += __shfl_xor(ss, 1); ss += __shfl_xor(ss, 2); ss += __shfl_xor(ss, 4);
        const float rstd = 1.0f / sqrtf(ss * (1.f / 128.f) + NORM_EPS);
        unsigned yw[8];
#pragma unroll
        for (int i = 0; i < 8; ++i) yw[i] = pk2(o[2 * i] * rstd * gsc[2 * i] * bflo(zw[i]), o[2 * i + 1] * rstd * gsc[2 * i + 1] * bfhi(zw[i]));
        *(GAS v4u*)zp = (v4u){yw[0], yw[1], yw[2], yw[3]}; *(GAS v4u*)(zp + 8) = (v4u){yw[4], yw[5], yw[6], yw[7]};
    }
}

__device__ __forceinline__ void final_phase(Frame& F) {
    const int gw = F.vcu * NWAVES + F.wave, NGW = F.G * NWAVES, lane = lane_id_();
    const float* stats = (const float*)(F.ws + WS_STATS);
    f32x4 gg[4];
#pragma unroll
    for (int j = 0; j < 4; ++j) gg[j] = ((const GAS f32x4*)F.in[I_POSTG])[lane + 64 * j];
    for (int m = gw; m < M; m += NGW) {
        float s = stats[(size_t)m * 16 + (lane & 15)];
        s += __shfl_xor(s, 1); s += __shfl_xor(s, 2); s += __shfl_xor(s, 4); s += __shfl_xor(s, 8);
        const float rstd = 1.0f / sqrtf(s * (1.f / D) + NORM_EPS);
        GAS f32x4* yp = (GAS f32x4*)(F.out + (size_t)m * D) + lane; const GAS f32x4* xp = (const GAS f32x4*)(F.in[I_X] + (size_t)m * D) + lane;
#pragma unroll
        for (int j = 0; j < 4; ++j) { const f32x4 y = yp[64 * j], x = xp[64 * j]; yp[64 * j] = x + y * rstd * gg[j]; }
    }
}

struct Args { const float* in[19]; float* out; unsigned char* ws; int ph_lo, ph_hi; };
__global__ void __launch_bounds__(NWAVES * 64, 2) fwd_kernel(Args args) {
    extern __shared__ __attribute__((aligned(16))) unsigned char lds[];
    cg::grid_group grid = cg::this_grid();
    Frame F;
    F.lds = (LAS unsigned char*)lds;
    F.wave = __builtin_amdgcn_readfirstlane((int)threadIdx.x >> 6);
    F.G = gridDim.x; { const int bx = blockIdx.x; F.vcu = (F.G % 8 == 0) ? (bx % 8) * (F.G / 8) + bx / 8 : bx; }
#pragma unroll
    for (int i = 0; i < 19; ++i) F.in[i] = args.in[i];
    F.out = args.out; F.ws = args.ws;
    unsigned char* ws = args.ws;
    const int lo = args.ph_lo, hi = args.ph_hi;
#define IN(k) (lo <= (k) && (k) < hi)
    const bool lane0w0 = (F.wave == 0) && (lane_id_() == 0);
    if (lane0w0) { ((volatile LAS unsigned*)(F.lds + MISC_OFF))[0] = 0u; ((volatile LAS unsigned*)(F.lds + MISC_OFF))[1] = 0u; }
    __syncthreads();
    XcdBarrier bar = xcd_barrier_post((unsigned*)(ws + WS_CTL) + 1024, (volatile LAS unsigned*)(F.lds + MISC_OFF), lane0w0);
#define SEAM(k) do { if (IN(k) && IN((k) + 1)) { if ((k) == 0) { __syncthreads(); grid.sync(); } else { xcd_barrier(bar, (F.wave == 0) && (lane_id_() == 0)); } } } while (0)

    if (IN(0)) { p0_prologue(F); }
    SEAM(0);
    if (IN(1)) {
        pg8::Gemm g{(const pg8::bf16_t*)(ws + WS_U), (const pg8::bf16_t*)(ws + WS_WIN), M, 6144, D}; pg8::StaticOrder S; S.init(M, 6144, F.G, (int)blockIdx.x);
        pg8::EpiSplit E{(pg8::bf16_t*)(ws + WS_XR), SLOT / 2, 0x100310u, attn_body::C2};
        pg8::gemm_phase<pg8::EpiSplit, pg8::StaticOrder, PG8_ALIGN, PG8_SP2>(F.lds, g, S, E, F.wave);
    }
    SEAM(1);
    if (IN(2)) {
        scan_phase<false>(F);
        const attn_body::AttnTensors AT{(const attn_body::bf16*)(ws + WS_Q), (const attn_body::bf16*)(ws + WS_K), (const attn_body::bf16*)(ws + WS_V), (attn_body::bf16*)F.out};
        const attn_body::StaticOrder AS(F.vcu, F.G); attn_body::attn_phase<attn_body::StaticOrder>((char*)lds, AT, AS, F.wave);
    }
    SEAM(2);
    if (IN(3)) {
        { pg8::Gemm g{(const pg8::bf16_t*)(ws + WS_U), (const pg8::bf16_t*)(ws + WS_WIN) + (size_t)6144 * D, M, 2048, D}; pg8::StaticOrder S; S.init(M, 2048, F.G, (int)blockIdx.x);
          pg8::EpiSplit E{(pg8::bf16_t*)(ws + WS_Q), SLOT / 2, 0x22u, 1.0f};
          pg8::gemm_phase<pg8::EpiSplit, pg8::StaticOrder, PG8_ALIGN, PG8_SP2>(F.lds, g, S, E, F.wave); }
        scan_phase<true>(F);
        combine_phase(F);
    }
    SEAM(3);
    if (IN(4)) {
        { pg8::Gemm g{(const pg8::bf16_t*)(ws + WS_ZR), (const pg8::bf16_t*)(ws + WS_WR), M, D, D}; pg8::StaticOrder S; S.init(M, D, F.G, (int)blockIdx.x);
          pg8::EpiGate<false> E{(const pg8::bf16_t*)(ws + WS_Q), (pg8::bf16_t*)(ws + WS_V)};
          pg8::gemm_phase<pg8::EpiGate<false>, pg8::StaticOrder, PG8_ALIGN, PG8_SP2>(F.lds, g, S, E, F.wave); }
        { pg8::Gemm g{(const pg8::bf16_t*)(ws + WS_ZA), (const pg8::bf16_t*)(ws + WS_WA), M, D, D}; pg8::StaticOrder S; S.init(M, D, F.G, (int)blockIdx.x);
          pg8::EpiGate<true> E{(const pg8::bf16_t*)(ws + WS_K), (pg8::bf16_t*)(ws + WS_V)};
          pg8::gemm_phase<pg8::EpiGate<true>, pg8::StaticOrder, PG8_ALIGN, PG8_SP2>(F.lds, g, S, E, F.wave); }
    }
    SEAM(4);
    if (IN(5)) {
        pg8::Gemm g{(const pg8::bf16_t*)(ws + WS_V), (const pg8::bf16_t*)(ws + WS_WO), M, D, D}; pg8::StaticOrder S; S.init(M, D, F.G, (int)blockIdx.x);
        pg8::EpiF32Stats E{F.out, (float*)(ws + WS_STATS)};
        pg8::gemm_phase<pg8::EpiF32Stats, pg8::StaticOrder, PG8_ALIGN, PG8_SP2>(F.lds, g, S, E, F.wave);
    }
    SEAM(5);
    if (IN(6)) { final_phase(F); }
#undef IN
#undef SEAM
}

extern "C" void kernel_launch(void* const* d_in, const int* in_sizes, int n_in, void* d_out, int out_size, void* d_ws, size_t ws_size, hipStream_t stream) {
    static int grid = 0;
    if (grid == 0) {
        if (n_in != 19 || in_sizes[0] != M * D || out_size != M * D || ws_size < WS_END) { fprintf(stderr, "kernel_launch: unexpected shapes (n_in %d, in0 %d, out %d, ws %zu)\n", n_in, n_in > 0 ? in_sizes[0] : -1, out_size, ws_size); grid = -1; return; }
        int dev = 0, cus = 0, per_cu = 0;
        if (hipGetDevice(&dev) != hipSuccess || hipDeviceGetAttribute(&cus, hipDeviceAttributeMultiprocessorCount, dev) != hipSuccess) { grid = -1; return; }
        if (hipFuncSetAttribute((const void*)fwd_kernel, hipFuncAttributeMaxDynamicSharedMemorySize, LDS_BYTES) != hipSuccess) { fprintf(stderr, "kernel_launch: hipFuncSetAttribute failed\n"); grid = -1; return; }
        if (hipOccupancyMaxActiveBlocksPerMultiprocessor(&per_cu, (const void*)fwd_kernel, NWAVES * 64, LDS_BYTES) != hipSuccess || per_cu < 1) { fprintf(stderr, "kernel_launch: occupancy query says %d\n", per_cu); (void)hipGetLastError(); grid = -1; return; }
        grid = cus;
    }
    if (grid < 0) return;
    if (hipMemsetAsync((char*)d_ws + WS_CTL, 0, CTL_ZERO_BYTES, stream) != hipSuccess) { fprintf(stderr, "kernel_launch: hipMemsetAsync failed\n"); return; }
    Args a{};
    for (int i = 0; i < 19; ++i) a.in[i] = (const float*)d_in[i];
    a.out = (float*)d_out; a.ws = (unsigned char*)d_ws; a.ph_lo = 0; a.ph_hi = 7;
    void* kargs[] = {&a};
    const hipError_t e = hipLaunchCooperativeKernel((const void*)fwd_kernel, dim3(grid), dim3(NWAVES * 64), kargs, LDS_BYTES, stream);
    if (e != hipSuccess) fprintf(stderr, "kernel_launch: cooperative launch failed: %s (grid %d)\n", hipGetErrorString(e), grid);
}
```

Before: 1.673 ms.

## Process full 128-wide V per attention unit instead of splitting V halves

Each attention work unit now computes the full 128-wide value output per head, where before it handled one 64-wide half. This removes the duplicated QK^T, softmax and K loads across the two halves. V LDS slots are doubled, the PV step uses four accumulators, and the inner loop is rescheduled so exp/pack work interleaves with PV MFMAs. The max is tracked with explicit subtraction instead of a negated-bias MFMA init. The work scheduler is changed to pair query blocks to balance causal load. In exchange it raises register pressure and LDS use, and the MISC offset in LDS is moved.

```diff
diff --git a/kernel.hip b/kernel.hip
--- a/kernel.hip
+++ b/kernel.hip
@@ -235,9 +235,8 @@
 using s16x4=__attribute__((ext_vector_type(4)))short;
 using f32x16=__attribute__((ext_vector_type(16)))float;
 using u32x4=__attribute__((ext_vector_type(4)))unsigned;
-constexpr int BATCH=8,NHEAD=16,SEQ=4096,D=64,DM=NHEAD*D,OPITCH=2048;
+constexpr int BATCH=8,NHEAD=16,SEQ=4096,D=64,DM=NHEAD*D,OPITCH=2048,VW=128;
 constexpr int NW=8,QBLK=32,QB=QBLK*NW,KVBLK=64,NQB=SEQ/QB;
-constexpr int ATTN_PITCH=DM, ATTN_UNIT_ROWS=QB;
 __device__ __forceinline__ int crow(int r,int hi){return (r&3)+8*(r>>2)+4*hi;}
 #define SBAR() __builtin_amdgcn_sched_barrier(0)
 __device__ __forceinline__ void cmask(f32x16&p0,f32x16&p1,int jb,int qrel,int hi){
@@ -245,38 +244,30 @@
   #pragma unroll
   for(int r=0;r<16;++r){int kv=kb+(r&3)+8*(r>>2); if(kv>qrel)p0[r]=NEG; if(kv+32>qrel)p1[r]=NEG;}
 }
-
-constexpr int NSLOT=3, SLOTB=8192;
-constexpr int LDS_K=0, LDS_V=NSLOT*SLOTB, LDS_WS=2*NSLOT*SLOTB, LDS_OST=LDS_WS+NW*64*4, LDS_BYTES=LDS_OST+NW*4096;
+constexpr int NSLOT=3, SLOTK=8192, SLOTV=16384, OSTP=272;
+constexpr int LDS_K=0, LDS_V=NSLOT*SLOTK, LDS_WS=LDS_V+NSLOT*SLOTV, LDS_OST=LDS_WS+NW*64*4, LDS_BYTES=LDS_OST+NW*32*OSTP;
 constexpr float C2=0.125f*1.4426950408889634f;
 __device__ __forceinline__ void glds16(const void*gsrc,unsigned lds_dst){unsigned keep;
   asm volatile("s_mov_b32 %0, m0\n\ts_mov_b32 m0, %2\n\ts_nop 0\n\tglobal_load_lds_dwordx4 %1, off\n\ts_mov_b32 m0, %0":"=&s"(keep):"v"(gsrc),"s"(lds_dst):"memory");}
 __device__ __forceinline__ float max3f(float a,float b,float c){float r;asm("v_max3_f32 %0, %1, %2, %3":"=v"(r):"v"(a),"v"(b),"v"(c));return r;}
 __device__ __forceinline__ float max2f(float a,float b){float r;asm("v_max_f32_e32 %0, %1, %2":"=v"(r):"v"(a),"v"(b));return r;}
-__device__ __forceinline__ float fadd_s(float a,float b){float r;asm("v_add_f32_e32 %0, %1, %2":"=v"(r):"v"(a),"v"(b));return r;}
 __device__ __forceinline__ float fsub_s(float a,float b){float r;asm("v_sub_f32_e32 %0, %1, %2":"=v"(r):"v"(a),"v"(b));return r;}
 typedef float f32x2_t __attribute__((ext_vector_type(2))); typedef __bf16 bf16x2_t __attribute__((ext_vector_type(2)));
 __device__ __forceinline__ unsigned cvtpk_s(float lo,float hi){f32x2_t v={lo,hi};bf16x2_t b=__builtin_convertvector(v,bf16x2_t);return __builtin_bit_cast(unsigned,b);}
 #define WAIT_BAR(N) asm volatile("s_waitcnt vmcnt(" #N ") lgkmcnt(0)\n\ts_barrier":::"memory")
-
-__device__ __forceinline__ void qkt(f32x16&p0,f32x16&p1,const char*Kslot,const bf16x8*qr,const f32x16&negm,int r32,int hi){
+#define MFMA(a,b,c) __builtin_amdgcn_mfma_f32_32x32x16_bf16(a,b,c,0,0,0)
+__device__ __forceinline__ void qkt(f32x16&p0,f32x16&p1,const char*Kslot,const bf16x8*qr,int r32,int hi){
   const char*kb=Kslot+hi*1024+r32*16;
   #pragma unroll
   for(int d0=0;d0<4;++d0){
     const bf16x8 b0=*reinterpret_cast<const bf16x8*>(kb+d0*2048);
     const bf16x8 b1=*reinterpret_cast<const bf16x8*>(kb+d0*2048+512);
-    if(d0==0){p0=__builtin_amdgcn_mfma_f32_32x32x16_bf16(b0,qr[0],negm,0,0,0);p1=__builtin_amdgcn_mfma_f32_32x32x16_bf16(b1,qr[0],negm,0,0,0);}
-    else{p0=__builtin_amdgcn_mfma_f32_32x32x16_bf16(b0,qr[d0],p0,0,0,0);p1=__builtin_amdgcn_mfma_f32_32x32x16_bf16(b1,qr[d0],p1,0,0,0);}}
+    if(d0==0){p0=MFMA(b0,qr[0],f32x16{});p1=MFMA(b1,qr[0],f32x16{});}
+    else{p0=MFMA(b0,qr[d0],p0);p1=MFMA(b1,qr[d0],p1);}}
 }
 typedef __attribute__((address_space(3))) const char* lds_cptr;
 typedef short v4i16_t __attribute__((ext_vector_type(4)));
-__device__ __forceinline__ void kload8(bf16x8*kf,lds_cptr kp){
-  kf[0]=*(const __attribute__((address_space(3))) bf16x8*)(kp);      kf[1]=*(const __attribute__((address_space(3))) bf16x8*)(kp+512);
-  kf[2]=*(const __attribute__((address_space(3))) bf16x8*)(kp+2048); kf[3]=*(const __attribute__((address_space(3))) bf16x8*)(kp+2560);
-  kf[4]=*(const __attribute__((address_space(3))) bf16x8*)(kp+4096); kf[5]=*(const __attribute__((address_space(3))) bf16x8*)(kp+4608);
-  kf[6]=*(const __attribute__((address_space(3))) bf16x8*)(kp+6144); kf[7]=*(const __attribute__((address_space(3))) bf16x8*)(kp+6656);
-}
-__device__ __forceinline__ void kload2(bf16x8*kf,lds_cptr kp,int j){ kf[2*j]=*(const __attribute__((address_space(3))) bf16x8*)(kp+j*2048); kf[2*j+1]=*(const __attribute__((address_space(3))) bf16x8*)(kp+j*2048+512); }
+#define KLD(p) (*(const __attribute__((address_space(3))) bf16x8*)(p))
 __device__ __forceinline__ s16x4 vtr(lds_cptr p){ return __builtin_bit_cast(s16x4,__builtin_amdgcn_ds_read_tr16_b64_v4i16((__attribute__((address_space(3))) v4i16_t*)p)); }
 __device__ __forceinline__ float rowmax(const f32x16&p0,const f32x16&p1){
   float a=max3f(p0[0],p0[1],p1[0]),b=max3f(p0[2],p0[3],p1[1]);a=max3f(a,p1[2],p1[3]);
@@ -286,178 +277,219 @@
   auto rr=__builtin_amdgcn_permlane32_swap(__float_as_uint(m),__float_as_uint(m),false,false);
   return max2f(__uint_as_float(rr[0]),__uint_as_float(rr[1]));
 }
-__device__ __forceinline__ void pv(f32x16*o,int vb,bf16x8 pa0,bf16x8 pa1,bf16x8 pa2,bf16x8 pa3){
+__device__ __forceinline__ void pv4(f32x16*o,int vb,bf16x8 pa0,bf16x8 pa1,bf16x8 pa2,bf16x8 pa3){
   #pragma unroll
-  for(int d0=0;d0<2;++d0){s16x4 lo[4],hi[4];
+  for(int d0=0;d0<4;++d0){s16x4 lo[4],hi[4];
     #pragma unroll
     for(int ks=0;ks<4;++ks){
       asm volatile("ds_read_b64_tr_b16 %0,%1 offset:%c2":"=&v"(lo[ks]):"v"(vb),"i"(d0*4096+ks*1024):"memory");
       asm volatile("ds_read_b64_tr_b16 %0,%1 offset:%c2":"=&v"(hi[ks]):"v"(vb),"i"(d0*4096+ks*1024+512):"memory");}
     asm volatile("s_waitcnt lgkmcnt(0)":::"memory");SBAR();
     #define PK(k) (bf16x8){lo[k][0],lo[k][1],lo[k][2],lo[k][3],hi[k][0],hi[k][1],hi[k][2],hi[k][3]}
-    o[d0]=__builtin_amdgcn_mfma_f32_32x32x16_bf16(pa0,PK(0),o[d0],0,0,0);
-    o[d0]=__builtin_amdgcn_mfma_f32_32x32x16_bf16(pa1,PK(1),o[d0],0,0,0);
-    o[d0]=__builtin_amdgcn_mfma_f32_32x32x16_bf16(pa2,PK(2),o[d0],0,0,0);
-    o[d0]=__builtin_amdgcn_mfma_f32_32x32x16_bf16(pa3,PK(3),o[d0],0,0,0);
+    o[d0]=MFMA(pa0,PK(0),o[d0]);
+    o[d0]=MFMA(pa1,PK(1),o[d0]);
+    o[d0]=MFMA(pa2,PK(2),o[d0]);
+    o[d0]=MFMA(pa3,PK(3),o[d0]);
     #undef PK
   }
 }
-
 #ifndef ATTN_STORE16
 #define ATTN_STORE16(p,v) (*(u32x4*)(p)=(v))
 #endif
-template<int THRL> __device__ __forceinline__ void attn_unit(int b,int h,int vh,int qb,const bf16*Q,const bf16*__restrict__ K,const bf16*__restrict__ V,bf16*O,char*shm,const int wave_){
-  const int lane=lane_id_(),r32=lane&31,hi=lane>>5; const int wid=wave_; const int tid=wid*64+lane;
+template<int THRL> __device__ __forceinline__ void attn_unit(int b,int h,int qb,const bf16*Q,const bf16*__restrict__ K,const bf16*__restrict__ V,bf16*O,char*shm,const int wave_){
+  const int lane=lane_id_(),r32=lane&31,hi=lane>>5; const int wid=wave_;
   const long rowbase=(long)b*SEQ; const int q0=qb*QB;
   const bf16*Qw=Q+(rowbase+q0+wid*QBLK)*DM+h*D;
-  const bf16*Kh=K+rowbase*DM+h*D,*Vh=V+rowbase*DM+(h>>1)*128+vh*64;
+  const bf16*Kh=K+rowbase*DM+h*D,*Vh=V+rowbase*DM+(h>>1)*VW;
   const unsigned lds0=(unsigned)(uintptr_t)shm;
   float*wsf=(float*)(shm+LDS_WS)+wid*64;
   const bf16*ksrc=Kh+(long)lane*DM+wid*8;
   const bf16*vsrc=Vh+(long)(16*(wid&3)+(lane>>2))*DM+(wid>>2)*32+(lane&3)*8;
   const unsigned kdst=lds0+LDS_K+wid*1024, vdst=lds0+LDS_V+wid*1024;
   #define DMA_K(t,slot) glds16(ksrc+(long)(t)*KVBLK*DM,(unsigned)__builtin_amdgcn_readfirstlane(kdst+(slot)))
-  #define DMA_V(t,slot) glds16(vsrc+(long)(t)*KVBLK*DM,(unsigned)__builtin_amdgcn_readfirstlane(vdst+(slot)))
+  #define DMA_V(t,slot) do{ glds16(vsrc+(long)(t)*KVBLK*DM,(unsigned)__builtin_amdgcn_readfirstlane(vdst+(slot))); glds16(vsrc+(long)(t)*KVBLK*DM+64,(unsigned)__builtin_amdgcn_readfirstlane(vdst+(slot)+8192)); }while(0)
   const char*Kbase=shm+LDS_K; bf16x8 kf[8];
   const lds_cptr shm3=(lds_cptr)shm; const lds_cptr kp0=shm3+LDS_K+hi*1024+r32*16; const lds_cptr vp0=shm3+LDS_V+((lane>>4)&1)*32+(lane&3)*8+(4*hi+((lane&15)>>2))*64;
   const int NT=(q0+QB)/KVBLK;
-  DMA_K(0,0);DMA_V(0,0);DMA_K(1,SLOTB);
+  DMA_K(0,0);DMA_V(0,0);DMA_K(1,SLOTK);
   bf16x8 qr[4];
   #pragma unroll
   for(int d0=0;d0<4;++d0)qr[d0]=*reinterpret_cast<const bf16x8*>(&Qw[(long)r32*DM+d0*16+hi*8]);
-  float mhat=0.f,l_reg=0.f;f32x16 o[2];o[0]=f32x16{};o[1]=f32x16{};f32x16 negm=f32x16{};asm volatile("":"+v"(negm));
+  float mhat=0.f,l_reg=0.f;f32x16 o[4];o[0]=f32x16{};o[1]=f32x16{};o[2]=f32x16{};o[3]=f32x16{};
   const int qrel=wid*QBLK+r32;
   #define CMASK(P0,P1,t) do{int jb_=(t)-(NT-4); if(jb_>=0)cmask(P0,P1,jb_,qrel,hi);}while(0)
   bool resc=false;
-  #define START(P0,P1) do{ const float rm=rowmax(P0,P1); resc=false; \
-    { const float dl=rm; mhat=fadd_s(mhat,dl); \
-      _Pragma("unroll") for(int r=0;r<16;++r){P0[r]=fsub_s(P0[r],dl);P1[r]=fsub_s(P1[r],dl);} \
-      _Pragma("unroll") for(int r=0;r<16;++r)negm[r]=-mhat; asm volatile("":"+v"(negm)); } \
-    _Pragma("unroll") for(int r=0;r<16;++r)P0[r]=__builtin_amdgcn_exp2f(P0[r]); }while(0)
   #define RESC() do{ if(resc){ asm volatile("s_waitcnt lgkmcnt(0)":::"memory"); \
-      _Pragma("unroll") for(int d_=0;d_<2;++d_) _Pragma("unroll") for(int r=0;r<16;++r)o[d_][r]*=wsf[crow(r,hi)]; } }while(0)
-  f32x16 pA0,pA1,pB0,pB1;
-  int sl_prev=0,sl_cur=0,sl_next=SLOTB;
-  #define ROT() do{sl_prev=sl_cur;sl_cur=sl_next;sl_next=(sl_next==(NSLOT-1)*SLOTB)?0:sl_next+SLOTB;}while(0)
-  DMA_K(2,2*SLOTB);
+      _Pragma("unroll") for(int r=0;r<16;++r){ const float f_=wsf[crow(r,hi)]; o[0][r]*=f_; o[1][r]*=f_; o[2][r]*=f_; o[3][r]*=f_; } } }while(0)
+  f32x16 C0,C1; u32x4 pwa0,pwa1,pwa2,pwa3;
+  int sk_prev=0,sk_cur=0,sk_next=SLOTK, sv_prev=0,sv_cur=0,sv_next=SLOTV;
+  #define ROT() do{sk_prev=sk_cur;sk_cur=sk_next;sk_next=(sk_next==(NSLOT-1)*SLOTK)?0:sk_next+SLOTK; sv_prev=sv_cur;sv_cur=sv_next;sv_next=(sv_next==(NSLOT-1)*SLOTV)?0:sv_next+SLOTV;}while(0)
+  #define PKW(P,B) cvtpk_s(P[B],P[B+1])
+  DMA_K(2,2*SLOTK);
+  WAIT_BAR(4);
+  qkt(C0,C1,Kbase,qr,r32,hi);asm volatile("s_nop 15\n\ts_nop 7":"+v"(C0),"+v"(C1));CMASK(C0,C1,0);
+  { const float rm=rowmax(C0,C1); mhat=rm;
+    _Pragma("unroll") for(int r=0;r<16;++r){C0[r]=fsub_s(C0[r],rm);C1[r]=fsub_s(C1[r],rm);}
+    _Pragma("unroll") for(int r=0;r<16;++r){C0[r]=__builtin_amdgcn_exp2f(C0[r]);C1[r]=__builtin_amdgcn_exp2f(C1[r]);}
+    float s_=0.f; _Pragma("unroll") for(int r=0;r<16;++r)s_+=C0[r]+C1[r]; l_reg=s_;
+    pwa0=(u32x4){PKW(C0,0),PKW(C0,2),PKW(C0,4),PKW(C0,6)};pwa1=(u32x4){PKW(C0,8),PKW(C0,10),PKW(C0,12),PKW(C0,14)};pwa2=(u32x4){PKW(C1,0),PKW(C1,2),PKW(C1,4),PKW(C1,6)};pwa3=(u32x4){PKW(C1,8),PKW(C1,10),PKW(C1,12),PKW(C1,14)}; }
+  WAIT_BAR(0);
+  DMA_K(3,0);DMA_V(1,SLOTV);
+  ROT();
+  { _Pragma("unroll") for(int j=0;j<8;++j)kf[j]=KLD(kp0+sk_cur+(j>>1)*2048+(j&1)*512); }
   WAIT_BAR(3);
-  qkt(pA0,pA1,Kbase,qr,negm,r32,hi);asm volatile("s_nop 15\n\ts_nop 7":"+v"(pA0),"+v"(pA1));CMASK(pA0,pA1,0);
-  START(pA0,pA1);
-  _Pragma("unroll") for(int r=0;r<16;++r)pA1[r]=__builtin_amdgcn_exp2f(pA1[r]);
-  WAIT_BAR(0);
-  DMA_K(3,0);DMA_V(1,SLOTB);
-  ROT();
-  kload8(kf,kp0+sl_cur);
-  WAIT_BAR(2);
-  s16x4 vlo[8],vhi[8]; u32x4 pw0,pw1,pw2,pw3;
-  #define PKW(P,B) cvtpk_s(P[B],P[B+1])
-  #define PAF(k) __builtin_bit_cast(bf16x8,pw##k)
+  s16x4 vlo[16],vhi[16];
+  #define PAF(S,k) __builtin_bit_cast(bf16x8,pw##S##k)
   #define VFR(i) (bf16x8){vlo[i][0],vlo[i][1],vlo[i][2],vlo[i][3],vhi[i][0],vhi[i][1],vhi[i][2],vhi[i][3]}
   #define PIN(x) asm volatile("":"+v"(x))
   #define MX3(a,b,c) __builtin_fmaxf(__builtin_fmaxf((a),(b)),(c))
-  #define GAPA(MF,A0,A1,A2,A3,W0,W1,PW) do{ MF; sacc+=A0; sacc+=A1; sacc+=A2; sacc+=A3; PIN(sacc); W0; W1; PIN(PW); SBAR(); }while(0)
   #define EX(v) __builtin_amdgcn_exp2f(v)
-  #define GAPB(MF,X,B) do{ MF; X[B]=EX(X[B]); X[B+1]=EX(X[B+1]); X[B+2]=EX(X[B+2]); X[B+3]=EX(X[B+3]); PIN(X); SBAR(); }while(0)
-  #define VRD(i) do{ vlo[i]=vtr(vp_+(((i)>>2)*4096+((i)&3)*1024)); vhi[i]=vtr(vp_+(((i)>>2)*4096+((i)&3)*1024+512)); }while(0)
-  #define KRD(G,j) do{ if(G){ kload2(kf,kp0+sl_next,j); SBAR(); } }while(0)
-  #define STEP(C0,C1,P0,P1,t,GK,GV,GL) do{ SBAR(); \
-    const lds_cptr vp_=vp0+sl_prev; \
-    VRD(0); SBAR(); float sacc=(P0[0]+P0[1]); \
-    GAPA(C0=__builtin_amdgcn_mfma_f32_32x32x16_bf16(kf[0],qr[0],negm,0,0,0), P0[2],P0[3],P0[4],P0[5],     pw0[0]=PKW(P0,0), pw0[1]=PKW(P0,2), pw0); \
-    GAPA(C1=__builtin_amdgcn_mfma_f32_32x32x16_bf16(kf[1],qr[0],negm,0,0,0), P0[6],P0[7],P0[8],P0[9],     pw0[2]=PKW(P0,4), pw0[3]=PKW(P0,6), pw0); \
-    VRD(4); SBAR(); GAPA(C0=__builtin_amdgcn_mfma_f32_32x32x16_bf16(kf[2],qr[1],C0,0,0,0),   P0[10],P0[11],P0[12],P0[13], pw1[0]=PKW(P0,8), pw1[1]=PKW(P0,10), pw1); \
-    GAPA(C1=__builtin_amdgcn_mfma_f32_32x32x16_bf16(kf[3],qr[1],C1,0,0,0),   P0[14],P0[15],P1[0],P1[1],   pw1[2]=PKW(P0,12),pw1[3]=PKW(P0,14), pw1); \
-    VRD(1); SBAR(); GAPA(C0=__builtin_amdgcn_mfma_f32_32x32x16_bf16(kf[4],qr[2],C0,0,0,0),   P1[2],P1[3],P1[4],P1[5],     pw2[0]=PKW(P1,0), pw2[1]=PKW(P1,2), pw2); \
-    GAPA(C1=__builtin_amdgcn_mfma_f32_32x32x16_bf16(kf[5],qr[2],C1,0,0,0),   P1[6],P1[7],P1[8],P1[9],     pw2[2]=PKW(P1,4), pw2[3]=PKW(P1,6), pw2); \
-    VRD(5); SBAR(); GAPA(C0=__builtin_amdgcn_mfma_f32_32x32x16_bf16(kf[6],qr[3],C0,0,0,0),   P1[10],P1[11],P1[12],P1[13], pw3[0]=PKW(P1,8), pw3[1]=PKW(P1,10), pw3); \
-    GAPA(C1=__builtin_amdgcn_mfma_f32_32x32x16_bf16(kf[7],qr[3],C1,0,0,0),   P1[14],P1[15],0.f,0.f,       pw3[2]=PKW(P1,12),pw3[3]=PKW(P1,14), pw3); \
-    l_reg+=sacc; \
-    if(GK){DMA_K((t)+3,sl_cur);} if(GV){DMA_V((t)+1,sl_next);} \
+  #define VRDL(i) vlo[i]=vtr(vp_+(((i)>>2)*4096+((i)&3)*1024))
+  #define VRDH(i) vhi[i]=vtr(vp_+(((i)>>2)*4096+((i)&3)*1024+512))
+  #define STEP_AB(t,GK,GV,GL) do{ SBAR(); \
+    const lds_cptr vp_=vp0+sv_prev; \
+     C0=MFMA(kf[0],qr[0],f32x16{}); SBAR(); \
+     C1=MFMA(kf[1],qr[0],f32x16{}); SBAR(); \
+    VRDL(0); SBAR(); C0=MFMA(kf[2],qr[1],C0); SBAR(); \
+    VRDH(0); SBAR(); C1=MFMA(kf[3],qr[1],C1); SBAR(); \
+    VRDL(4); SBAR(); C0=MFMA(kf[4],qr[2],C0); SBAR(); \
+    VRDH(4); SBAR(); C1=MFMA(kf[5],qr[2],C1); SBAR(); \
+    VRDL(8); SBAR(); C0=MFMA(kf[6],qr[3],C0); SBAR(); \
+    VRDH(8); SBAR(); C1=MFMA(kf[7],qr[3],C1); SBAR(); \
+    if(GK){DMA_K((t)+3,sk_cur);} if(GV){DMA_V((t)+1,sv_next);} \
     CMASK(C0,C1,t); \
     { float a=MX3(C0[0],C0[1],C1[0]),b=MX3(C0[2],C0[3],C1[1]); a=MX3(a,C1[2],C1[3]); \
       _Pragma("unroll") for(int r=4;r<16;r+=4){a=MX3(a,C0[r],C0[r+1]);b=MX3(b,C0[r+2],C0[r+3]);a=MX3(a,C1[r],C1[r+1]);b=MX3(b,C1[r+2],C1[r+3]);} \
       float rm=__builtin_fmaxf(a,b); { auto rr=__builtin_amdgcn_permlane32_swap(__float_as_uint(rm),__float_as_uint(rm),false,false); rm=__builtin_fmaxf(__uint_as_float(rr[0]),__uint_as_float(rr[1])); } \
       resc=false; \
+      rm-=mhat; \
       if(__builtin_expect(__any(rm>(float)THRL),0)){ const float dl=__builtin_fmaxf(rm,0.f); mhat+=dl; \
-        _Pragma("unroll") for(int r=0;r<16;++r){C0[r]-=dl;C1[r]-=dl;} \
-        _Pragma("unroll") for(int r=0;r<16;++r)negm[r]=-mhat; asm volatile("":"+v"(negm)); \
-        const float f=__builtin_amdgcn_exp2f(-dl); l_reg*=f; { int l2_=lane_id_(); asm volatile("":"+v"(l2_)); if(l2_<32)((float*)(shm+LDS_WS))[wid*64+l2_]=f; } resc=true; } } \
-    SBAR(); \
-    VRD(2); SBAR(); GAPB(o[0]=__builtin_amdgcn_mfma_f32_32x32x16_bf16(PAF(0),VFR(0),o[0],0,0,0), C0,0); \
-    VRD(6); SBAR(); GAPB(o[1]=__builtin_amdgcn_mfma_f32_32x32x16_bf16(PAF(0),VFR(4),o[1],0,0,0), C0,4); \
-    VRD(3); SBAR(); KRD(GL,0); GAPB(o[0]=__builtin_amdgcn_mfma_f32_32x32x16_bf16(PAF(1),VFR(1),o[0],0,0,0), C0,8); \
-    VRD(7); SBAR(); KRD(GL,1); GAPB(o[1]=__builtin_amdgcn_mfma_f32_32x32x16_bf16(PAF(1),VFR(5),o[1],0,0,0), C0,12); \
-    KRD(GL,2); GAPB(o[0]=__builtin_amdgcn_mfma_f32_32x32x16_bf16(PAF(2),VFR(2),o[0],0,0,0), C1,0); \
-    KRD(GL,3); GAPB(o[1]=__builtin_amdgcn_mfma_f32_32x32x16_bf16(PAF(2),VFR(6),o[1],0,0,0), C1,4); \
-    GAPB(o[0]=__builtin_amdgcn_mfma_f32_32x32x16_bf16(PAF(3),VFR(3),o[0],0,0,0), C1,8); \
-    GAPB(o[1]=__builtin_amdgcn_mfma_f32_32x32x16_bf16(PAF(3),VFR(7),o[1],0,0,0), C1,12); \
+        const float f=__builtin_amdgcn_exp2f(-dl); l_reg*=f; if(hi==0)wsf[r32]=f; resc=true; } \
+      _Pragma("unroll") for(int r=0;r<16;++r){C0[r]-=mhat;C1[r]-=mhat;} } \
+    SBAR(); float sacc=0.f; \
+    VRDL(12); VRDH(12); SBAR(); o[0]=MFMA(PAF(a,0),VFR(0),o[0]); C0[0]=EX(C0[0]); C0[1]=EX(C0[1]); PIN(C0); SBAR(); \
+    VRDL(1); VRDH(1); SBAR(); o[1]=MFMA(PAF(a,0),VFR(4),o[1]); C0[2]=EX(C0[2]); C0[3]=EX(C0[3]); PIN(C0); sacc+=(C0[0]+C0[1]); PIN(sacc); SBAR(); \
+    VRDL(5); VRDH(5); SBAR(); o[2]=MFMA(PAF(a,0),VFR(8),o[2]); C0[4]=EX(C0[4]); C0[5]=EX(C0[5]); PIN(C0); sacc+=(C0[2]+C0[3]); PIN(sacc); SBAR(); \
+    VRDL(9); VRDH(9); SBAR(); o[3]=MFMA(PAF(a,0),VFR(12),o[3]); C0[6]=EX(C0[6]); C0[7]=EX(C0[7]); PIN(C0); sacc+=(C0[4]+C0[5]); PIN(sacc); SBAR(); \
+    VRDL(13); VRDH(13); if(GL){ kf[0]=KLD(kp0+sk_next+0); } SBAR(); o[0]=MFMA(PAF(a,1),VFR(1),o[0]); C0[8]=EX(C0[8]); C0[9]=EX(C0[9]); PIN(C0); sacc+=(C0[6]+C0[7]); PIN(sacc); pwa0[0]=PKW(C0,0); PIN(pwa0); SBAR(); \
+    VRDL(2); VRDH(2); if(GL){ kf[1]=KLD(kp0+sk_next+512); } SBAR(); o[1]=MFMA(PAF(a,1),VFR(5),o[1]); C0[10]=EX(C0[10]); C0[11]=EX(C0[11]); PIN(C0); sacc+=(C0[8]+C0[9]); PIN(sacc); pwa0[1]=PKW(C0,2); PIN(pwa0); SBAR(); \
+    VRDL(6); VRDH(6); if(GL){ kf[2]=KLD(kp0+sk_next+2048); } SBAR(); o[2]=MFMA(PAF(a,1),VFR(9),o[2]); C0[12]=EX(C0[12]); C0[13]=EX(C0[13]); PIN(C0); sacc+=(C0[10]+C0[11]); PIN(sacc); pwa0[2]=PKW(C0,4); PIN(pwa0); SBAR(); \
+    VRDL(10); VRDH(10); if(GL){ kf[3]=KLD(kp0+sk_next+2560); } SBAR(); o[3]=MFMA(PAF(a,1),VFR(13),o[3]); C0[14]=EX(C0[14]); C0[15]=EX(C0[15]); PIN(C0); sacc+=(C0[12]+C0[13]); PIN(sacc); pwa0[3]=PKW(C0,6); PIN(pwa0); SBAR(); \
+    VRDL(14); VRDH(14); if(GL){ kf[4]=KLD(kp0+sk_next+4096); } SBAR(); o[0]=MFMA(PAF(a,2),VFR(2),o[0]); C1[0]=EX(C1[0]); C1[1]=EX(C1[1]); PIN(C1); sacc+=(C0[14]+C0[15]); PIN(sacc); pwa1[0]=PKW(C0,8); PIN(pwa1); SBAR(); \
+    VRDL(3); VRDH(3); if(GL){ kf[5]=KLD(kp0+sk_next+4608); } SBAR(); o[1]=MFMA(PAF(a,2),VFR(6),o[1]); C1[2]=EX(C1[2]); C1[3]=EX(C1[3]); PIN(C1); sacc+=(C1[0]+C1[1]); PIN(sacc); pwa1[1]=PKW(C0,10); PIN(pwa1); SBAR(); \
+    VRDL(7); VRDH(7); if(GL){ kf[6]=KLD(kp0+sk_next+6144); } SBAR(); o[2]=MFMA(PAF(a,2),VFR(10),o[2]); C1[4]=EX(C1[4]); C1[5]=EX(C1[5]); PIN(C1); sacc+=(C1[2]+C1[3]); PIN(sacc); pwa1[2]=PKW(C0,12); PIN(pwa1); SBAR(); \
+    VRDL(11); VRDH(11); if(GL){ kf[7]=KLD(kp0+sk_next+6656); } SBAR(); o[3]=MFMA(PAF(a,2),VFR(14),o[3]); C1[6]=EX(C1[6]); C1[7]=EX(C1[7]); PIN(C1); sacc+=(C1[4]+C1[5]); PIN(sacc); pwa1[3]=PKW(C0,14); PIN(pwa1); SBAR(); \
+    VRDL(15); VRDH(15); SBAR(); o[0]=MFMA(PAF(a,3),VFR(3),o[0]); C1[8]=EX(C1[8]); C1[9]=EX(C1[9]); PIN(C1); sacc+=(C1[6]+C1[7]); PIN(sacc); pwa2[0]=PKW(C1,0); PIN(pwa2); SBAR(); \
+    o[1]=MFMA(PAF(a,3),VFR(7),o[1]); C1[10]=EX(C1[10]); C1[11]=EX(C1[11]); PIN(C1); sacc+=(C1[8]+C1[9]); PIN(sacc); pwa2[1]=PKW(C1,2); PIN(pwa2); SBAR(); \
+    o[2]=MFMA(PAF(a,3),VFR(11),o[2]); C1[12]=EX(C1[12]); C1[13]=EX(C1[13]); PIN(C1); sacc+=(C1[10]+C1[11]); PIN(sacc); pwa2[2]=PKW(C1,4); PIN(pwa2); SBAR(); \
+    o[3]=MFMA(PAF(a,3),VFR(15),o[3]); C1[14]=EX(C1[14]); C1[15]=EX(C1[15]); PIN(C1); sacc+=(C1[12]+C1[13]); PIN(sacc); pwa2[3]=PKW(C1,6); PIN(pwa2); SBAR(); \
+    sacc+=(C1[14]+C1[15]); pwa3[0]=PKW(C1,8); pwa3[1]=PKW(C1,10); pwa3[2]=PKW(C1,12); pwa3[3]=PKW(C1,14); PIN(pwa3); l_reg+=sacc; \
     }while(0)
+  #define STEP_BA(t,GK,GV,GL) do{ SBAR(); \
+    const lds_cptr vp_=vp0+sv_prev; \
+     C0=MFMA(kf[0],qr[0],f32x16{}); SBAR(); \
+     C1=MFMA(kf[1],qr[0],f32x16{}); SBAR(); \
+    VRDL(0); SBAR(); C0=MFMA(kf[2],qr[1],C0); SBAR(); \
+    VRDH(0); SBAR(); C1=MFMA(kf[3],qr[1],C1); SBAR(); \
+    VRDL(4); SBAR(); C0=MFMA(kf[4],qr[2],C0); SBAR(); \
+    VRDH(4); SBAR(); C1=MFMA(kf[5],qr[2],C1); SBAR(); \
+    VRDL(8); SBAR(); C0=MFMA(kf[6],qr[3],C0); SBAR(); \
+    VRDH(8); SBAR(); C1=MFMA(kf[7],qr[3],C1); SBAR(); \
+    if(GK){DMA_K((t)+3,sk_cur);} if(GV){DMA_V((t)+1,sv_next);} \
+    CMASK(C0,C1,t); \
+    { float a=MX3(C0[0],C0[1],C1[0]),b=MX3(C0[2],C0[3],C1[1]); a=MX3(a,C1[2],C1[3]); \
+      _Pragma("unroll") for(int r=4;r<16;r+=4){a=MX3(a,C0[r],C0[r+1]);b=MX3(b,C0[r+2],C0[r+3]);a=MX3(a,C1[r],C1[r+1]);b=MX3(b,C1[r+2],C1[r+3]);} \
+      float rm=__builtin_fmaxf(a,b); { auto rr=__builtin_amdgcn_permlane32_swap(__float_as_uint(rm),__float_as_uint(rm),false,false); rm=__builtin_fmaxf(__uint_as_float(rr[0]),__uint_as_float(rr[1])); } \
+      resc=false; \
+      rm-=mhat; \
+      if(__builtin_expect(__any(rm>(float)THRL),0)){ const float dl=__builtin_fmaxf(rm,0.f); mhat+=dl; \
+        const float f=__builtin_amdgcn_exp2f(-dl); l_reg*=f; if(hi==0)wsf[r32]=f; resc=true; } \
+      _Pragma("unroll") for(int r=0;r<16;++r){C0[r]-=mhat;C1[r]-=mhat;} } \
+    SBAR(); float sacc=0.f; \
+    VRDL(12); VRDH(12); SBAR(); o[0]=MFMA(PAF(a,0),VFR(0),o[0]); C0[0]=EX(C0[0]); C0[1]=EX(C0[1]); PIN(C0); SBAR(); \
+    VRDL(1); VRDH(1); SBAR(); o[1]=MFMA(PAF(a,0),VFR(4),o[1]); C0[2]=EX(C0[2]); C0[3]=EX(C0[3]); PIN(C0); sacc+=(C0[0]+C0[1]); PIN(sacc); SBAR(); \
+    VRDL(5); VRDH(5); SBAR(); o[2]=MFMA(PAF(a,0),VFR(8),o[2]); C0[4]=EX(C0[4]); C0[5]=EX(C0[5]); PIN(C0); sacc+=(C0[2]+C0[3]); PIN(sacc); SBAR(); \
+    VRDL(9); VRDH(9); SBAR(); o[3]=MFMA(PAF(a,0),VFR(12),o[3]); C0[6]=EX(C0[6]); C0[7]=EX(C0[7]); PIN(C0); sacc+=(C0[4]+C0[5]); PIN(sacc); SBAR(); \
+    VRDL(13); VRDH(13); if(GL){ kf[0]=KLD(kp0+sk_next+0); } SBAR(); o[0]=MFMA(PAF(a,1),VFR(1),o[0]); C0[8]=EX(C0[8]); C0[9]=EX(C0[9]); PIN(C0); sacc+=(C0[6]+C0[7]); PIN(sacc); pwa0[0]=PKW(C0,0); PIN(pwa0); SBAR(); \
+    VRDL(2); VRDH(2); if(GL){ kf[1]=KLD(kp0+sk_next+512); } SBAR(); o[1]=MFMA(PAF(a,1),VFR(5),o[1]); C0[10]=EX(C0[10]); C0[11]=EX(C0[11]); PIN(C0); sacc+=(C0[8]+C0[9]); PIN(sacc); pwa0[1]=PKW(C0,2); PIN(pwa0); SBAR(); \
+    VRDL(6); VRDH(6); if(GL){ kf[2]=KLD(kp0+sk_next+2048); } SBAR(); o[2]=MFMA(PAF(a,1),VFR(9),o[2]); C0[12]=EX(C0[12]); C0[13]=EX(C0[13]); PIN(C0); sacc+=(C0[10]+C0[11]); PIN(sacc); pwa0[2]=PKW(C0,4); PIN(pwa0); SBAR(); \
+    VRDL(10); VRDH(10); if(GL){ kf[3]=KLD(kp0+sk_next+2560); } SBAR(); o[3]=MFMA(PAF(a,1),VFR(13),o[3]); C0[14]=EX(C0[14]); C0[15]=EX(C0[15]); PIN(C0); sacc+=(C0[12]+C0[13]); PIN(sacc); pwa0[3]=PKW(C0,6); PIN(pwa0); SBAR(); \
+    VRDL(14); VRDH(14); if(GL){ kf[4]=KLD(kp0+sk_next+4096); } SBAR(); o[0]=MFMA(PAF(a,2),VFR(2),o[0]); C1[0]=EX(C1[0]); C1[1]=EX(C1[1]); PIN(C1); sacc+=(C0[14]+C0[15]); PIN(sacc); pwa1[0]=PKW(C0,8); PIN(pwa1); SBAR(); \
+    VRDL(3); VRDH(3); if(GL){ kf[5]=KLD(kp0+sk_next+4608); } SBAR(); o[1]=MFMA(PAF(a,2),VFR(6),o[1]); C1[2]=EX(C1[2]); C1[3]=EX(C1[3]); PIN(C1); sacc+=(C1[0]+C1[1]); PIN(sacc); pwa1[1]=PKW(C0,10); PIN(pwa1); SBAR(); \
+    VRDL(7); VRDH(7); if(GL){ kf[6]=KLD(kp0+sk_next+6144); } SBAR(); o[2]=MFMA(PAF(a,2),VFR(10),o[2]); C1[4]=EX(C1[4]); C1[5]=EX(C1[5]); PIN(C1); sacc+=(C1[2]+C1[3]); PIN(sacc); pwa1[2]=PKW(C0,12); PIN(pwa1); SBAR(); \
+    VRDL(11); VRDH(11); if(GL){ kf[7]=KLD(kp0+sk_next+6656); } SBAR(); o[3]=MFMA(PAF(a,2),VFR(14),o[3]); C1[6]=EX(C1[6]); C1[7]=EX(C1[7]); PIN(C1); sacc+=(C1[4]+C1[5]); PIN(sacc); pwa1[3]=PKW(C0,14); PIN(pwa1); SBAR(); \
+    VRDL(15); VRDH(15); SBAR(); o[0]=MFMA(PAF(a,3),VFR(3),o[0]); C1[8]=EX(C1[8]); C1[9]=EX(C1[9]); PIN(C1); sacc+=(C1[6]+C1[7]); PIN(sacc); pwa2[0]=PKW(C1,0); PIN(pwa2); SBAR(); \
+    o[1]=MFMA(PAF(a,3),VFR(7),o[1]); C1[10]=EX(C1[10]); C1[11]=EX(C1[11]); PIN(C1); sacc+=(C1[8]+C1[9]); PIN(sacc); pwa2[1]=PKW(C1,2); PIN(pwa2); SBAR(); \
+    o[2]=MFMA(PAF(a,3),VFR(11),o[2]); C1[12]=EX(C1[12]); C1[13]=EX(C1[13]); PIN(C1); sacc+=(C1[10]+C1[11]); PIN(sacc); pwa2[2]=PKW(C1,4); PIN(pwa2); SBAR(); \
+    o[3]=MFMA(PAF(a,3),VFR(15),o[3]); C1[14]=EX(C1[14]); C1[15]=EX(C1[15]); PIN(C1); sacc+=(C1[12]+C1[13]); PIN(sacc); pwa2[3]=PKW(C1,6); PIN(pwa2); SBAR(); \
+    sacc+=(C1[14]+C1[15]); pwa3[0]=PKW(C1,8); pwa3[1]=PKW(C1,10); pwa3[2]=PKW(C1,12); pwa3[3]=PKW(C1,14); PIN(pwa3); l_reg+=sacc; \
+    }while(0)
+
   int t=1;
   #undef CMASK
   #define CMASK(P0,P1,t) do{}while(0)
   for(;t+5<NT;t+=2){
-    STEP(pB0,pB1,pA0,pA1,t,true,true,true);     WAIT_BAR(2); RESC(); ROT();
-    STEP(pA0,pA1,pB0,pB1,t+1,true,true,true);   WAIT_BAR(2); RESC(); ROT();
+    STEP_AB(t,true,true,true);     WAIT_BAR(3); RESC(); ROT();
+    STEP_BA(t+1,true,true,true);   WAIT_BAR(3); RESC(); ROT();
   }
   #undef CMASK
   #define CMASK(P0,P1,t) do{int jb_=(t)-(NT-4); if(jb_>=0)cmask(P0,P1,jb_,qrel,hi);}while(0)
-  #define ENDW(tt) do{ if((tt)+3<NT){WAIT_BAR(2);} else if((tt)+2<NT){WAIT_BAR(1);} else {WAIT_BAR(0);} }while(0)
+  #define ENDW(tt) do{ if((tt)+3<NT){WAIT_BAR(3);} else if((tt)+2<NT){WAIT_BAR(2);} else {WAIT_BAR(0);} }while(0)
   for(;t+1<NT;t+=2){
-    STEP(pB0,pB1,pA0,pA1,t,(t+3<NT),(t+1<NT),(t+1<NT));       ENDW(t);   RESC(); ROT();
-    STEP(pA0,pA1,pB0,pB1,t+1,(t+4<NT),(t+2<NT),(t+2<NT));     ENDW(t+1); RESC(); ROT();
+    STEP_AB(t,(t+3<NT),(t+1<NT),(t+1<NT));       ENDW(t);   RESC(); ROT();
+    STEP_BA(t+1,(t+4<NT),(t+2<NT),(t+2<NT));     ENDW(t+1); RESC(); ROT();
   }
-  STEP(pB0,pB1,pA0,pA1,NT-1,false,false,false); RESC();
-  { float sacc=pB0[0]+pB0[1]; _Pragma("unroll") for(int r=2;r<16;++r)sacc+=pB0[r]; _Pragma("unroll") for(int r=0;r<16;++r)sacc+=pB1[r]; l_reg+=sacc;
-    pw0=(u32x4){PKW(pB0,0),PKW(pB0,2),PKW(pB0,4),PKW(pB0,6)};pw1=(u32x4){PKW(pB0,8),PKW(pB0,10),PKW(pB0,12),PKW(pB0,14)};pw2=(u32x4){PKW(pB1,0),PKW(pB1,2),PKW(pB1,4),PKW(pB1,6)};pw3=(u32x4){PKW(pB1,8),PKW(pB1,10),PKW(pB1,12),PKW(pB1,14)};
-    SBAR(); pv(o,(int)(unsigned long)(vp0+sl_cur),PAF(0),PAF(1),PAF(2),PAF(3)); }
+  STEP_AB(NT-1,false,false,false); RESC();
+  SBAR(); pv4(o,(int)(unsigned long)(vp0+sv_cur),PAF(a,0),PAF(a,1),PAF(a,2),PAF(a,3));
   #undef PKW
   #undef PAF
   #undef VFR
   #undef PIN
   #undef MX3
-  #undef GAPA
-  #undef GAPB
   #undef EX
-  #undef VRD
-  #undef KRD
-  #undef STEP
+  #undef VRDL
+  #undef VRDH
+  #undef STEP_AB
+  #undef STEP_BA
   #undef ENDW
   {auto rr=__builtin_amdgcn_permlane32_swap(__float_as_uint(l_reg),__float_as_uint(l_reg),false,false);l_reg=__uint_as_float(rr[0])+__uint_as_float(rr[1]);}
   if(hi==0)wsf[32+r32]=l_reg;asm volatile("s_waitcnt lgkmcnt(0)":::"memory");
   float rli[16];
   #pragma unroll
   for(int r=0;r<16;++r)rli[r]=__builtin_amdgcn_rcpf(wsf[32+crow(r,hi)]);
-  bf16*Ow=O+(rowbase+q0+wid*QBLK)*OPITCH+h*128+vh*64;
-  { bf16*stg=(bf16*)(shm+LDS_OST)+wid*2048;
+  int l2_=lane_id_(); asm volatile("":"+v"(l2_));
+  bf16*Ow=O+(rowbase+q0+wid*QBLK)*OPITCH+h*VW;
+  { char*stg=shm+LDS_OST+wid*(32*OSTP);
     #pragma unroll
     for(int r=0;r<16;++r){const int orow=crow(r,hi);
       #pragma unroll
-      for(int d0=0;d0<2;++d0)stg[orow*64+d0*32+r32]=__float2bfloat16(o[d0][r]*rli[r]);}
+      for(int d0=0;d0<4;++d0)*(bf16*)(stg+orow*OSTP+(d0*32+r32)*2)=__float2bfloat16(o[d0][r]*rli[r]);}
     asm volatile("s_waitcnt lgkmcnt(0)":::"memory");
     #pragma unroll
-    for(int i=0;i<4;++i){const int row=i*8+(lane>>3),ch=lane&7; const u32x4 v=*(const u32x4*)(stg+row*64+ch*8); ATTN_STORE16(Ow+(long)row*OPITCH+ch*8,v);} }
+    for(int i=0;i<8;++i){const int row=i*4+(l2_>>4),ch=l2_&15; const u32x4 v=*(const u32x4*)(stg+row*OSTP+ch*16); ATTN_STORE16(Ow+(long)row*OPITCH+ch*8,v);} }
   asm volatile("s_waitcnt lgkmcnt(0)\n\ts_barrier":::"memory");
   #undef DMA_K
   #undef DMA_V
   #undef CMASK
-  #undef START
   #undef RESC
   #undef ROT
 }
 constexpr int ATTN_LDS_BYTES=LDS_BYTES;
 struct AttnTensors { const bf16* Q; const bf16* K; const bf16* V; bf16* O; };
-struct AttnUnit { int bh; int vh; int qb; };
+struct AttnUnit { int bh; int qb; };
 struct StaticOrder {
   int vcu, G;
   __device__ __forceinline__ explicit StaticOrder(int vcu_,int G_):vcu(vcu_),G(G_){}
-  __device__ __forceinline__ bool next(int i,AttnUnit&u)const{ const int s=vcu+(i>>4)*G; if(s>=BATCH*NHEAD*2)return false; u.bh=s>>1; u.vh=s&1; const int j=i&15; u.qb=(j&1)?(j>>1):(NQB-1-(j>>1)); return true; }
+  __device__ __forceinline__ bool next(int i,AttnUnit&u)const{ const int w=vcu+(i>>3)*G; if(w>=BATCH*NHEAD*2)return false; u.bh=w>>1; const int j=w&1,k=i&7,base=4*(k>>1); u.qb=(k&1)?(base+3-j):(base+j); return true; }
 };
 template<class Sched,int THRL=8> __device__ __forceinline__ void attn_phase(char*lds,const AttnTensors&T,const Sched&S,const int wave_){
   AttnUnit u;
-  for(int i=0;S.next(i,u);++i){ attn_unit<THRL>(u.bh/NHEAD,u.bh%NHEAD,u.vh,u.qb,T.Q,T.K,T.V,T.O,lds,wave_); }
+  for(int i=0;S.next(i,u);++i){ attn_unit<THRL>(u.bh/NHEAD,u.bh%NHEAD,u.qb,T.Q,T.K,T.V,T.O,lds,wave_); }
 }
 #undef SBAR
 #undef WAIT_BAR
+#undef MFMA
+#undef KLD
 }
 #define GAS __attribute__((address_space(1)))
 #define LAS __attribute__((address_space(3)))
@@ -542,7 +574,7 @@
 constexpr size_t WS_WIN = WS_MISC + 4 * MiB;
 constexpr size_t WS_WR = WS_MISC + 20 * MiB, WS_WA = WS_MISC + 22 * MiB, WS_WO = WS_MISC + 24 * MiB, WS_END = WS_MISC + 26 * MiB;
 constexpr int LDS_BYTES = 147456;
-constexpr int MISC_OFF = 131072 + 320;
+constexpr int MISC_OFF = 147456 - 256;
 
 typedef unsigned short bf16;
 typedef unsigned v4u __attribute__((ext_vector_type(4)));
```

Measured after the change: 1.474 ms. 11.9% less time.
